# Optimization experiments

Hardware: AMD Instinct MI355X
Metric: run time of the kernel (lower is better)

Reference implementation:

```python
"""Two-layer hybrid decoder trunk (YOCO-style dual path).

Layer 0 (mixer A): macaron half SwiGLU -> [gated short-conv mixer | memory cross-attention]
  sharing one combined input projection and one output projection -> macaron half SwiGLU.
Shared K/V: RMSNorm + one projection of the residual stream after the last A layer,
  with partial rotary on keys, reused by every B layer.
Layer 1 (mixer B): macaron half SwiGLU -> [causal differential attention on the shared K/V |
  memory cross-attention] with one combined query projection and one output projection ->
  macaron half SwiGLU. Final RMSNorm.

Inputs: x (BATCH, SEQ, D_MODEL) f32, mem (BATCH, 256, D_MODEL) f32, positions (BATCH, SEQ) int32,
plus weights. Output: (BATCH, SEQ, D_MODEL).
"""
import math
import jax, jax.numpy as jnp
from jax import lax

D_MODEL = 1024
BATCH = 2
SEQ = 8192
DEPTH = 2

N_MEM = 256
MEM_HEADS = 4
MEM_HEAD_DIM = 64
MEM_WIDTH = MEM_HEADS * MEM_HEAD_DIM
MIX_WIDTH = D_MODEL - MEM_WIDTH
CONV_WIDTH = 3
DIFF_HEAD_DIM = 64
DIFF_HEADS = MIX_WIDTH // (2 * DIFF_HEAD_DIM)
ROT_DIM = DIFF_HEAD_DIM // 4
ROPE_THETA = 500000.0
D_FF = ((8 * D_MODEL // 3 + 255) // 256) * 256
Q_BLOCK = 128
N_A = DEPTH // 2
N_B = DEPTH - N_A
EPS = 1e-6
MAX_POS_OFFSET = 4096


def rmsnorm(x, g):
    xf = x.astype(jnp.float32)
    y = xf * lax.rsqrt(jnp.mean(xf * xf, axis=-1, keepdims=True) + EPS)
    return (y * g.astype(jnp.float32)).astype(x.dtype)


def swiglu(x, w1, w2):
    gate, up = jnp.split(x @ w1, 2, axis=-1)
    return (jax.nn.silu(gate) * up) @ w2


def rope_tables(positions):
    inv_freq = ROPE_THETA ** (-jnp.arange(0, ROT_DIM, 2, dtype=jnp.float32) / ROT_DIM)
    ang = positions.astype(jnp.float32)[..., None] * inv_freq
    return jnp.cos(ang), jnp.sin(ang)


def partial_rope(x, cos, sin):
    bshape = cos.shape[:2] + (1,) * (x.ndim - 3) + cos.shape[-1:]
    c = cos.reshape(bshape)
    s = sin.reshape(bshape)
    xf = x.astype(jnp.float32)
    x1 = xf[..., :ROT_DIM // 2]
    x2 = xf[..., ROT_DIM // 2:ROT_DIM]
    out = jnp.concatenate([x1 * c - x2 * s, x2 * c + x1 * s, xf[..., ROT_DIM:]], axis=-1)
    return out.astype(x.dtype)


def memory_kv(mem, g, w):
    kv = rmsnorm(mem, g) @ w
    k, v = jnp.split(kv, 2, axis=-1)
    shp = mem.shape[:2] + (MEM_HEADS, MEM_HEAD_DIM)
    return k.reshape(shp), v.reshape(shp)


def memory_attention(q, k, v):
    b, s, _ = q.shape
    qh = q.reshape(b, s, MEM_HEADS, MEM_HEAD_DIM)
    sc = jnp.einsum('bshd,bmhd->bhsm', qh, k, preferred_element_type=jnp.float32) * (MEM_HEAD_DIM ** -0.5)
    p = jax.nn.softmax(sc, axis=-1)
    o = jnp.einsum('bhsm,bmhd->bshd', p, v.astype(jnp.float32))
    return o.reshape(b, s, MEM_WIDTH).astype(q.dtype)


def causal_short_conv(x, w):
    return lax.conv_general_dilated(
        x, w[:, None, :].astype(x.dtype), window_strides=(1,),
        padding=[(CONV_WIDTH - 1, 0)], dimension_numbers=('NWC', 'WIO', 'NWC'),
        feature_group_count=x.shape[-1])


def differential_attention(q, k, v, lam):
    b, s = q.shape[:2]
    scale = DIFF_HEAD_DIM ** -0.5
    key_idx = jnp.arange(s)
    vf = v.astype(jnp.float32)

    def q_block(start):
        qb = lax.dynamic_slice_in_dim(q, start, Q_BLOCK, axis=1)
        sc = jnp.einsum('bqhcd,bkhcd->bhcqk', qb, k, preferred_element_type=jnp.float32) * scale
        causal = (start + jnp.arange(Q_BLOCK))[:, None] >= key_idx[None, :]
        p = jax.nn.softmax(jnp.where(causal, sc, -jnp.inf), axis=-1)
        a = p[:, :, 0] - lam * p[:, :, 1]
        return jnp.einsum('bhqk,bkhe->bqhe', a, vf)

    starts = jnp.arange(s // Q_BLOCK) * Q_BLOCK
    out = lax.map(q_block, starts)
    return jnp.moveaxis(out, 0, 1).reshape(b, s, DIFF_HEADS, 2 * DIFF_HEAD_DIM).astype(v.dtype)


def setup_inputs(seed: int = 0) -> dict:
    key = jax.random.key(seed)
    ks = jax.random.split(key, 24)
    f32 = jnp.float32

    def nrm(k, shape, fan_in):
        return jax.random.normal(k, shape, f32) * (fan_in ** -0.5)

    def gain(k, shape):
        return 1.0 + 0.02 * jax.random.normal(k, shape, f32)

    x = jax.random.normal(ks[0], (BATCH, SEQ, D_MODEL), f32)
    mem = jax.random.normal(ks[1], (BATCH, N_MEM, D_MODEL), f32)
    offsets = jax.random.randint(ks[2], (BATCH, 1), 0, MAX_POS_OFFSET, dtype=jnp.int32)
    positions = (offsets + jnp.arange(SEQ, dtype=jnp.int32)[None, :]).astype(jnp.int32)
    return {
        "x": x,
        "mem": mem,
        "positions": positions,
        "ffn_pre_norm": gain(ks[3], (DEPTH, D_MODEL)),
        "ffn_pre_w1": nrm(ks[4], (DEPTH, D_MODEL, 2 * D_FF), D_MODEL),
        "ffn_pre_w2": nrm(ks[5], (DEPTH, D_FF, D_MODEL), D_FF),
        "mix_norm": gain(ks[6], (DEPTH, D_MODEL)),
        "mem_norm": gain(ks[7], (DEPTH, D_MODEL)),
        "mem_w_kv": nrm(ks[8], (DEPTH, D_MODEL, 2 * MEM_WIDTH), D_MODEL),
        "a_w_in": nrm(ks[9], (N_A, D_MODEL, 3 * MIX_WIDTH + MEM_WIDTH), D_MODEL),
        "a_conv_w": nrm(ks[10], (N_A, CONV_WIDTH, MIX_WIDTH), CONV_WIDTH),
        "a_w_out": nrm(ks[11], (N_A, MIX_WIDTH + MEM_WIDTH, D_MODEL), MIX_WIDTH + MEM_WIDTH),
        "kv_norm": gain(ks[12], (D_MODEL,)),
        "kv_w": nrm(ks[13], (D_MODEL, 2 * MIX_WIDTH), D_MODEL),
        "b_w_q": nrm(ks[14], (N_B, D_MODEL, MIX_WIDTH + MEM_WIDTH), D_MODEL),
        "b_lambda": 0.1 * jax.random.normal(ks[15], (N_B, 4, DIFF_HEAD_DIM), f32),
        "b_subln": gain(ks[16], (N_B, 2 * DIFF_HEAD_DIM)),
        "b_w_out": nrm(ks[17], (N_B, MIX_WIDTH + MEM_WIDTH, D_MODEL), MIX_WIDTH + MEM_WIDTH),
        "ffn_post_norm": gain(ks[18], (DEPTH, D_MODEL)),
        "ffn_post_w1": nrm(ks[19], (DEPTH, D_MODEL, 2 * D_FF), D_MODEL),
        "ffn_post_w2": nrm(ks[20], (DEPTH, D_FF, D_MODEL), D_FF),
        "final_norm": gain(ks[21], (D_MODEL,)),
    }


def reference(x, mem, positions, ffn_pre_norm, ffn_pre_w1, ffn_pre_w2, mix_norm, mem_norm,
              mem_w_kv, a_w_in, a_conv_w, a_w_out, kv_norm, kv_w, b_w_q, b_lambda, b_subln,
              b_w_out, ffn_post_norm, ffn_post_w1, ffn_post_w2, final_norm):
    b, s, _ = x.shape
    cos, sin = rope_tables(positions)
    h = x
    k_sh = None
    v_sh = None
    for l in range(DEPTH):
        if l == N_A:
            kv = rmsnorm(h, kv_norm) @ kv_w
            k_sh = partial_rope(kv[..., :MIX_WIDTH].reshape(b, s, DIFF_HEADS, 2, DIFF_HEAD_DIM), cos, sin)
            v_sh = kv[..., MIX_WIDTH:].reshape(b, s, DIFF_HEADS, 2 * DIFF_HEAD_DIM)

        h = h + 0.5 * swiglu(rmsnorm(h, ffn_pre_norm[l]), ffn_pre_w1[l], ffn_pre_w2[l])

        mk, mv = memory_kv(mem, mem_norm[l], mem_w_kv[l])
        u = rmsnorm(h, mix_norm[l])
        if l < N_A:
            proj = u @ a_w_in[l]
            b_gate = proj[..., :MIX_WIDTH]
            c_gate = proj[..., MIX_WIDTH:2 * MIX_WIDTH]
            x_in = proj[..., 2 * MIX_WIDTH:3 * MIX_WIDTH]
            q_mem = proj[..., 3 * MIX_WIDTH:]
            y_main = b_gate * causal_short_conv(c_gate * x_in, a_conv_w[l])
            y_mem = memory_attention(q_mem, mk, mv)
            h = h + jnp.concatenate([y_main, y_mem], axis=-1) @ a_w_out[l]
        else:
            j = l - N_A
            lam_init = 0.8 - 0.6 * math.exp(-0.3 * l)
            proj = u @ b_w_q[j]
            q = partial_rope(proj[..., :MIX_WIDTH].reshape(b, s, DIFF_HEADS, 2, DIFF_HEAD_DIM), cos, sin)
            q_mem = proj[..., MIX_WIDTH:]
            lp = b_lambda[j].astype(jnp.float32)
            lam = jnp.exp(jnp.sum(lp[0] * lp[1])) - jnp.exp(jnp.sum(lp[2] * lp[3])) + lam_init
            o = differential_attention(q, k_sh, v_sh, lam)
            y_main = (rmsnorm(o, b_subln[j]) * (1.0 - lam_init)).reshape(b, s, MIX_WIDTH)
            y_mem = memory_attention(q_mem, mk, mv)
            h = h + jnp.concatenate([y_main, y_mem], axis=-1) @ b_w_out[j]

        h = h + 0.5 * swiglu(rmsnorm(h, ffn_post_norm[l]), ffn_post_w1[l], ffn_post_w2[l])
    return rmsnorm(h, final_norm)
```

## Files before the change

kernel.hip:

```cpp
#include <hip/hip_runtime.h>
#include <cstdio>
#include <cstdint>
namespace pg8 {
#define PG8_LAS __attribute__((address_space(3)))
typedef unsigned short bf16_t;
typedef short bf16x8 __attribute__((ext_vector_type(8)));
typedef float f32x4 __attribute__((ext_vector_type(4)));
typedef unsigned u32x4 __attribute__((ext_vector_type(4)));
constexpr int BM = 256, BK = 64, HALF = 128, HTB = HALF * BK * 2  , STAGE_BYTES = 8 * HTB, NXCD = 8, WGM = 8;

__host__ __device__ __forceinline__ int lds_byte(int r, int c) { const int st = (r >> 4) * 2 + (c >> 5), rr = r & 15, cc = c & 31, ob = rr * 64 + cc * 2; return st * 1024 + (ob ^ (((ob >> 9) & 1) << 5)); }
__host__ __device__ __forceinline__ void stage_rc(int b, int& R, int& C) { const int st = b / 1024, sb = b % 1024, swz = sb ^ (((sb >> 9) & 1) << 5); R = (st >> 1) * 16 + swz / 64; C = (st & 1) * 32 + (swz % 64) / 2; }
__host__ __device__ __forceinline__ int perm32(int rho) { const int n = rho >> 4, i = rho & 15; return 8 * (i >> 2) + 4 * n + (i & 3); }

struct Unit { int pm, pn; };
struct Gemm { const bf16_t* A; const bf16_t* Bt; int M, N, K; };

struct StaticOrder {
    int nM, nN, nwg, G, c;
    __host__ __device__ void init(int M, int N, int G_, int c_) { nM = M / BM; nN = N / BM; nwg = nM * nN; G = G_; c = c_; }
    __host__ __device__ bool next(int i, Unit& u) const {
        const long L = (long)i * G + c; if (L >= nwg) return false;
        int wgid = (int)L; { const int q = nwg / NXCD, r = nwg % NXCD, xcd = wgid % NXCD, off = wgid / NXCD; wgid = (xcd < r ? xcd * (q + 1) : r * (q + 1) + (xcd - r) * q) + off; }
        const int nig = WGM * nN, gid = wgid / nig, fm = gid * WGM, gsz = (nM - fm) < WGM ? (nM - fm) : WGM;
        u.pm = fm + ((wgid % nig) % gsz); u.pn = (wgid % nig) / gsz; return true;
    }
    __device__ __forceinline__ void a_ready(const Unit&) const {}
    __device__ __forceinline__ void done(const Unit&) const {}
};
typedef float f32x2 __attribute__((ext_vector_type(2))); typedef __bf16 bf16x2_t __attribute__((ext_vector_type(2)));
__device__ __forceinline__ unsigned cvt_pk_bf16(float lo, float hi) { const f32x2 v = {lo, hi}; const bf16x2_t b = __builtin_convertvector(v, bf16x2_t); return __builtin_bit_cast(unsigned, b); }
constexpr float RMS_EPS = 1e-6f;
__device__ __forceinline__ void prefetch_stats(float (&pre)[8], const float* ssq, const Unit& u, int wr, int fr, int fq) {
    const float* p = ssq + (size_t)(u.pm * BM + wr * 64 + fr) * 4 + fq;
#pragma unroll
    for (int ai = 0; ai < 2; ++ai)
#pragma unroll
        for (int m = 0; m < 4; ++m) pre[ai * 4 + m] = p[(size_t)(ai * HALF + m * 16) * 4];
}
__device__ __forceinline__ float row_rstd(float part) {
    float s = part; s += __shfl_xor(s, 16); s += __shfl_xor(s, 32);
    return __builtin_amdgcn_rsqf(s * (1.0f / 1024.0f) + RMS_EPS);
}
__device__ __forceinline__ float silu_mul(float g, float u) { return g * u * __builtin_amdgcn_rcpf(1.0f + __builtin_amdgcn_exp2f(-1.4426950408889634f * g)); }
__device__ __forceinline__ void store16_wt(void* p, const u32x4 v) { asm volatile("global_store_dwordx4 %0, %1, off sc1\n\ts_nop 1" :: "v"(p), "v"(v) : "memory"); }
__device__ __forceinline__ u32x4 pack8(const f32x4 v0, const f32x4 v1) { u32x4 w; w.x = cvt_pk_bf16(v0[0], v0[1]); w.y = cvt_pk_bf16(v0[2], v0[3]); w.z = cvt_pk_bf16(v1[0], v1[1]); w.w = cvt_pk_bf16(v1[2], v1[3]); return w; }

struct EpiSwiGLU {
    static constexpr bool PERM = true, AFTER_DRAIN = false;
    bf16_t* O; int ldc; const float* ssq; int npre; bf16_t* O2; int ld2; const float* cs;
    __device__ __forceinline__ void prefetch(float (&pre)[8], const Unit& u, int wr, int fr, int fq) const { prefetch_stats(pre, ssq, u, wr, fr, fq); }
    __device__ __forceinline__ void operator()(const f32x4 (&acc)[2][2][4][2], const Unit& u, int wr, int wc, int fr, int fq, const float (&pre)[8]) const {
        const int row0 = u.pm * BM + wr * 64 + fr;
        if (u.pn < npre) {
            const int col0 = u.pn * BM + wc * 32 + 8 * fq; const bool rot = (u.pn < 3) && ((wc & 1) == 0) && (fq < 2);
#pragma unroll
            for (int ai = 0; ai < 2; ++ai)
#pragma unroll
                for (int m = 0; m < 4; ++m) { const int row = row0 + ai * HALF + m * 16; const float rs = row_rstd(pre[ai * 4 + m]);
                    f32x4 c4 = (f32x4){1.f, 1.f, 1.f, 1.f}, s4 = (f32x4){0.f, 0.f, 0.f, 0.f};
                    if (rot) { c4 = *(const f32x4*)(cs + (size_t)row * 16 + 4 * fq); s4 = *(const f32x4*)(cs + (size_t)row * 16 + 8 + 4 * fq); }
#pragma unroll
                    for (int bj = 0; bj < 2; ++bj) { const f32x4 v0 = acc[ai][bj][m][0] * rs, v1 = acc[ai][bj][m][1] * rs; f32x4 o0, o1;
                        o0[0] = v0[0] * c4[0] - v0[1] * s4[0]; o0[1] = v0[1] * c4[0] + v0[0] * s4[0]; o0[2] = v0[2] * c4[1] - v0[3] * s4[1]; o0[3] = v0[3] * c4[1] + v0[2] * s4[1];
                        o1[0] = v1[0] * c4[2] - v1[1] * s4[2]; o1[1] = v1[1] * c4[2] + v1[0] * s4[2]; o1[2] = v1[2] * c4[3] - v1[3] * s4[3]; o1[3] = v1[3] * c4[3] + v1[2] * s4[3];
                        store16_wt(O2 + (size_t)row * ld2 + col0 + bj * HALF, pack8(o0, o1)); } }
            return;
        }
        const int col0 = (u.pn - npre) * HALF + wc * 32 + 8 * fq;
#pragma unroll
        for (int ai = 0; ai < 2; ++ai)
#pragma unroll
            for (int m = 0; m < 4; ++m) { const int row = row0 + ai * HALF + m * 16; const float rs = row_rstd(pre[ai * 4 + m]), nt = rs * -1.4426950408889634f;
                f32x4 o[2];
#pragma unroll
                for (int n = 0; n < 2; ++n) { const f32x4 g = acc[ai][0][m][n], uu = acc[ai][1][m][n]; const f32x4 t = g * nt; f32x4 e;
                    e[0] = __builtin_amdgcn_exp2f(t[0]); e[1] = __builtin_amdgcn_exp2f(t[1]); e[2] = __builtin_amdgcn_exp2f(t[2]); e[3] = __builtin_amdgcn_exp2f(t[3]);
                    const f32x4 d = e + 1.0f; f32x4 r;
                    r[0] = __builtin_amdgcn_rcpf(d[0]); r[1] = __builtin_amdgcn_rcpf(d[1]); r[2] = __builtin_amdgcn_rcpf(d[2]); r[3] = __builtin_amdgcn_rcpf(d[3]);
                    o[n] = ((g * rs) * r) * (uu * rs); }
                store16_wt(O + (size_t)row * ldc + col0, pack8(o[0], o[1])); }
    }
};
__device__ __forceinline__ float bfl(unsigned w) { return __builtin_bit_cast(float, w << 16); }
__device__ __forceinline__ float bfh(unsigned w) { return __builtin_bit_cast(float, w & 0xffff0000u); }
struct EpiRes {
    static constexpr bool PERM = true, AFTER_DRAIN = false;
    bf16_t* hb; float* ssq; float scale; PG8_LAS float* red;
    __device__ __forceinline__ void prefetch(float (&pre)[8], const Unit&, int, int, int) const {}
    __device__ __forceinline__ void operator()(const f32x4 (&acc)[2][2][4][2], const Unit& u, int wr, int wc, int fr, int fq, const float (&pre)[8]) const {
        const int rl0 = wr * 64 + fr, row0 = u.pm * BM + rl0, col0 = u.pn * BM + wc * 32 + 8 * fq;
#pragma unroll
        for (int ai = 0; ai < 2; ++ai)
#pragma unroll
            for (int m = 0; m < 4; ++m) { const int row = row0 + ai * HALF + m * 16; bf16_t* p = hb + (size_t)row * 1024 + col0; float ss = 0.f;
#pragma unroll
                for (int bj = 0; bj < 2; ++bj) { const u32x4 w = *(const u32x4*)(p + bj * HALF);
                    const f32x4 b0 = (f32x4){bfl(w.x), bfh(w.x), bfl(w.y), bfh(w.y)}, b1 = (f32x4){bfl(w.z), bfh(w.z), bfl(w.w), bfh(w.w)};
                    const f32x4 o0 = b0 + acc[ai][bj][m][0] * scale, o1 = b1 + acc[ai][bj][m][1] * scale;
                    store16_wt(p + bj * HALF, pack8(o0, o1));
                    const f32x4 q = o0 * o0 + o1 * o1; ss += (q[0] + q[1]) + (q[2] + q[3]); }
                ss += __shfl_xor(ss, 16); ss += __shfl_xor(ss, 32);
                if (fq == 0) red[(rl0 + ai * HALF + m * 16) * 4 + wc] = ss; }
        asm volatile("s_waitcnt lgkmcnt(0)" ::: "memory"); __builtin_amdgcn_s_barrier(); asm volatile("" ::: "memory");
        const int tid = (wr * 4 + wc) * 64 + fq * 16 + fr;
        if (tid < BM) { const f32x4 v = *(const PG8_LAS f32x4*)(red + tid * 4); ssq[(size_t)(u.pm * BM + tid) * 4 + u.pn] = (v[0] + v[1]) + (v[2] + v[3]); }
        asm volatile("s_waitcnt lgkmcnt(0)" ::: "memory"); __builtin_amdgcn_s_barrier(); asm volatile("" ::: "memory");
    }
};
struct EpiScale {
    static constexpr bool PERM = true, AFTER_DRAIN = false;
    bf16_t* O; int ldc; const float* ssq;
    __device__ __forceinline__ void prefetch(float (&pre)[8], const Unit& u, int wr, int fr, int fq) const { prefetch_stats(pre, ssq, u, wr, fr, fq); }
    __device__ __forceinline__ void operator()(const f32x4 (&acc)[2][2][4][2], const Unit& u, int wr, int wc, int fr, int fq, const float (&pre)[8]) const {
        const int row0 = u.pm * BM + wr * 64 + fr, col0 = u.pn * BM + wc * 32 + 8 * fq;
#pragma unroll
        for (int ai = 0; ai < 2; ++ai)
#pragma unroll
            for (int m = 0; m < 4; ++m) { const int row = row0 + ai * HALF + m * 16; const float rs = row_rstd(pre[ai * 4 + m]);
#pragma unroll
                for (int bj = 0; bj < 2; ++bj) store16_wt(O + (size_t)row * ldc + col0 + bj * HALF, pack8(acc[ai][bj][m][0] * rs, acc[ai][bj][m][1] * rs)); }
    }
};
struct EpiRope {
    static constexpr bool PERM = true, AFTER_DRAIN = false;
    bf16_t* O; int ldc; const float* ssq; const float* cs; float rscale;
    __device__ __forceinline__ void prefetch(float (&pre)[8], const Unit& u, int wr, int fr, int fq) const { prefetch_stats(pre, ssq, u, wr, fr, fq); }
    __device__ __forceinline__ void operator()(const f32x4 (&acc)[2][2][4][2], const Unit& u, int wr, int wc, int fr, int fq, const float (&pre)[8]) const {
        const int row0 = u.pm * BM + wr * 64 + fr, col0 = u.pn * BM + wc * 32 + 8 * fq;
        const bool ropet = u.pn < 3, rot = ropet && ((wc & 1) == 0) && (fq < 2);
        const float sc = ropet ? rscale : 1.0f;
#pragma unroll
        for (int ai = 0; ai < 2; ++ai)
#pragma unroll
            for (int m = 0; m < 4; ++m) { const int row = row0 + ai * HALF + m * 16; const float rs = row_rstd(pre[ai * 4 + m]) * sc;
                f32x4 c4 = (f32x4){1.f, 1.f, 1.f, 1.f}, s4 = (f32x4){0.f, 0.f, 0.f, 0.f};
                if (rot) { c4 = *(const f32x4*)(cs + (size_t)row * 16 + 4 * fq); s4 = *(const f32x4*)(cs + (size_t)row * 16 + 8 + 4 * fq); }
#pragma unroll
                for (int bj = 0; bj < 2; ++bj) { const f32x4 v0 = acc[ai][bj][m][0] * rs, v1 = acc[ai][bj][m][1] * rs; f32x4 o0, o1;
                    o0[0] = v0[0] * c4[0] - v0[1] * s4[0]; o0[1] = v0[1] * c4[0] + v0[0] * s4[0]; o0[2] = v0[2] * c4[1] - v0[3] * s4[1]; o0[3] = v0[3] * c4[1] + v0[2] * s4[1];
                    o1[0] = v1[0] * c4[2] - v1[1] * s4[2]; o1[1] = v1[1] * c4[2] + v1[0] * s4[2]; o1[2] = v1[2] * c4[3] - v1[3] * s4[3]; o1[3] = v1[3] * c4[3] + v1[2] * s4[3];
                    store16_wt(O + (size_t)row * ldc + col0 + bj * HALF, pack8(o0, o1)); } }
    }
};

template <class Epi, class Sched, bool ALIGN_EPI = false, bool SP2 = false>
__device__ __forceinline__ void gemm_phase(PG8_LAS unsigned char* lds, const Gemm g, const Sched& S, const Epi& E) {
    int tid_ = threadIdx.x; asm volatile("" : "+v"(tid_));
    const int tid = tid_, wid = __builtin_amdgcn_readfirstlane(tid >> 6), lane = tid & 63, wr = wid >> 2, wc = wid & 3, fr = lane & 15, fq = lane >> 4;
    const int K = g.K, nt = K / BK;
    unsigned voffA[2], voffB[2];
#pragma unroll
    for (int i = 0; i < 2; ++i) { int R, C; stage_rc(tid * 16 + i * 8192, R, C); const int Rb = Epi::PERM ? ((R & ~31) + perm32(R & 31)) : R;
        voffA[i] = (unsigned)(R * K + C) * 2u; voffB[i] = (unsigned)(Rb * K + C) * 2u; }
    const size_t kstep = (size_t)(BK * 2);
    const size_t hstep = (size_t)HALF * K * 2;
    const size_t tstep = 2 * hstep;
    const unsigned ldsw = (unsigned)wid * 1024u;
    const int aoff = lds_byte(wr * 64 + fr, fq * 8), boff = lds_byte(wc * 32 + fr, fq * 8);
#define PG8_SA(b, h) (((b) * 2 + (h)) * HTB)
#define PG8_SB(b, h) ((4 + (b) * 2 + (h)) * HTB)
#define PG8_STAGE(bufoff, gbase, voff) do { _Pragma("unroll") for (int _i = 0; _i < 2; ++_i) \
        __builtin_amdgcn_global_load_lds((const unsigned*)((const char*)(gbase) + (voff)[_i]), (PG8_LAS unsigned*)(lds + (bufoff) + ldsw + _i * 8192), 16, 0, 0); } while (0)
#define PG8_LDA(dst, b, h) do { _Pragma("unroll") for (int m = 0; m < 4; ++m) _Pragma("unroll") for (int k = 0; k < 2; ++k) dst[m][k] = *(const PG8_LAS bf16x8*)(lds + PG8_SA(b, h) + aoff + m * 2048 + k * 1024); } while (0)
#define PG8_LDB(dst, b, h) do { _Pragma("unroll") for (int n = 0; n < 2; ++n) _Pragma("unroll") for (int k = 0; k < 2; ++k) dst[n][k] = *(const PG8_LAS bf16x8*)(lds + PG8_SB(b, h) + boff + n * 2048 + k * 1024); } while (0)
#define PG8_MMA(ai, bj, At, Bt) do { __builtin_amdgcn_s_setprio(1); _Pragma("unroll") for (int m = 0; m < 4; ++m) _Pragma("unroll") for (int n = 0; n < 2; ++n) _Pragma("unroll") for (int k = 0; k < 2; ++k) \
        acc[ai][bj][m][n] = __builtin_amdgcn_mfma_f32_16x16x32_bf16(Bt[n][k], At[m][k], acc[ai][bj][m][n], 0, 0, 0); __builtin_amdgcn_s_setprio(0); } while (0)
#define PG8_WAIT_V(n) asm volatile("s_waitcnt vmcnt(" #n ")" ::: "memory")
#define PG8_WAIT_L(n) asm volatile("s_waitcnt lgkmcnt(" #n ")" ::: "memory")
#define PG8_BAR __builtin_amdgcn_s_barrier()
#define PG8_SCHED __builtin_amdgcn_sched_barrier(0)
    Unit cur, nxt; int ui = 0;
    if (!S.next(0, cur)) return;
    f32x4 acc[2][2][4][2];
#pragma unroll
    for (int a = 0; a < 2; ++a)
#pragma unroll
        for (int b = 0; b < 2; ++b)
#pragma unroll
            for (int m = 0; m < 4; ++m)
#pragma unroll
                for (int n = 0; n < 2; ++n) acc[a][b][m][n] = (f32x4){0.f, 0.f, 0.f, 0.f};
    bf16x8 At[4][2], B0[2][2], B1[2][2]; float pre[8] = {0.f, 0.f, 0.f, 0.f, 0.f, 0.f, 0.f, 0.f};
    const char* cA = (const char*)g.A + (size_t)cur.pm * tstep; const char* cB = (const char*)g.Bt + (size_t)cur.pn * tstep;
    S.a_ready(cur);
    E.prefetch(pre, cur, wr, fr, fq);
    if constexpr (SP2) {
        PG8_STAGE(PG8_SB(0, 0), cB, voffB); PG8_STAGE(PG8_SB(0, 1), cB + hstep, voffB); PG8_STAGE(PG8_SA(0, 0), cA, voffA); PG8_STAGE(PG8_SA(0, 1), cA + hstep, voffA);
        if (wr == 1) PG8_BAR;
        PG8_WAIT_V(2); PG8_BAR;
        PG8_STAGE(PG8_SB(1, 0), cB + kstep, voffB); PG8_STAGE(PG8_SA(1, 0), cA + kstep, voffA); PG8_STAGE(PG8_SB(1, 1), cB + hstep + kstep, voffB);
        PG8_WAIT_V(6); PG8_BAR;
    } else {
        PG8_STAGE(PG8_SB(0, 0), cB, voffB); PG8_STAGE(PG8_SA(0, 0), cA, voffA); PG8_STAGE(PG8_SB(0, 1), cB + hstep, voffB); PG8_STAGE(PG8_SA(0, 1), cA + hstep, voffA);
        if (wr == 1) PG8_BAR;
        PG8_WAIT_V(4); PG8_BAR;
        PG8_STAGE(PG8_SB(1, 0), cB + kstep, voffB); PG8_STAGE(PG8_SA(1, 0), cA + kstep, voffA); PG8_STAGE(PG8_SB(1, 1), cB + hstep + kstep, voffB);
        PG8_WAIT_V(6); PG8_BAR;
    }
    for (;;) {
        const bool has_next = S.next(ui + 1, nxt);
        const char* nA = has_next ? (const char*)g.A + (size_t)nxt.pm * tstep : cA; const char* nB = has_next ? (const char*)g.Bt + (size_t)nxt.pn * tstep : cB;
        for (int t = 0; t < nt; t += 2) {
            const bool last = (t == nt - 2);
            const char* a1 = cA + (size_t)(t + 1) * kstep;
            const char* a2 = last ? nA : cA + (size_t)(t + 2) * kstep; const char* b2 = last ? nB : cB + (size_t)(t + 2) * kstep;
            const char* a3 = a2 + kstep; const char* b3 = b2 + kstep;
            if (last && has_next) S.a_ready(nxt);
            if constexpr (SP2) {
            PG8_LDB(B0, 0, 0); PG8_LDB(B1, 0, 1); PG8_SCHED; PG8_LDA(At, 0, 0); PG8_STAGE(PG8_SA(1, 1), a1 + hstep, voffA);
            PG8_WAIT_V(8); PG8_WAIT_L(0); PG8_BAR; PG8_MMA(0, 0, At, B0); PG8_MMA(0, 1, At, B1); PG8_BAR; PG8_SCHED;
            PG8_LDA(At, 0, 1); PG8_STAGE(PG8_SB(0, 0), b2, voffB); PG8_STAGE(PG8_SB(0, 1), b2 + hstep, voffB); PG8_STAGE(PG8_SA(0, 0), a2, voffA);
            PG8_WAIT_V(8); PG8_WAIT_L(0); PG8_BAR; PG8_MMA(1, 0, At, B0); PG8_MMA(1, 1, At, B1); PG8_BAR; PG8_SCHED;
            PG8_LDB(B0, 1, 0); PG8_LDB(B1, 1, 1); PG8_SCHED; PG8_LDA(At, 1, 0); PG8_STAGE(PG8_SA(0, 1), a2 + hstep, voffA);
            PG8_WAIT_V(8); PG8_WAIT_L(0); PG8_BAR; PG8_MMA(0, 0, At, B0); PG8_MMA(0, 1, At, B1); PG8_BAR; PG8_SCHED;
            PG8_LDA(At, 1, 1); PG8_STAGE(PG8_SB(1, 0), b3, voffB); PG8_STAGE(PG8_SB(1, 1), b3 + hstep, voffB); PG8_STAGE(PG8_SA(1, 0), a3, voffA);
            PG8_WAIT_V(8); PG8_WAIT_L(0); PG8_BAR; PG8_MMA(1, 0, At, B0); PG8_MMA(1, 1, At, B1); PG8_BAR; PG8_SCHED;
            } else {
            PG8_LDB(B0, 0, 0); PG8_SCHED; PG8_LDA(At, 0, 0); PG8_STAGE(PG8_SA(1, 1), a1 + hstep, voffA);
            PG8_WAIT_L(8); PG8_BAR; PG8_WAIT_L(0); PG8_MMA(0, 0, At, B0); PG8_BAR; PG8_SCHED;
            PG8_LDB(B1, 0, 1); PG8_STAGE(PG8_SB(0, 0), b2, voffB);
            PG8_BAR; PG8_WAIT_L(0); PG8_MMA(0, 1, At, B1); PG8_BAR;
            PG8_LDA(At, 0, 1); PG8_STAGE(PG8_SA(0, 0), a2, voffA);
            PG8_BAR; PG8_WAIT_L(0); PG8_MMA(1, 0, At, B0); PG8_BAR; PG8_SCHED;
            PG8_STAGE(PG8_SB(0, 1), b2 + hstep, voffB);
            PG8_WAIT_V(6); PG8_BAR; PG8_MMA(1, 1, At, B1); PG8_BAR;
            PG8_LDB(B0, 1, 0); PG8_SCHED; PG8_LDA(At, 1, 0); PG8_STAGE(PG8_SA(0, 1), a2 + hstep, voffA);
            PG8_WAIT_L(8); PG8_BAR; PG8_WAIT_L(0); PG8_MMA(0, 0, At, B0); PG8_BAR; PG8_SCHED;
            PG8_LDB(B1, 1, 1); PG8_STAGE(PG8_SB(1, 0), b3, voffB);
            PG8_BAR; PG8_WAIT_L(0); PG8_MMA(0, 1, At, B1); PG8_BAR;
            PG8_LDA(At, 1, 1); PG8_STAGE(PG8_SA(1, 0), a3, voffA);
            PG8_BAR; PG8_WAIT_L(0); PG8_MMA(1, 0, At, B0); PG8_BAR; PG8_SCHED;
            PG8_STAGE(PG8_SB(1, 1), b3 + hstep, voffB);
            PG8_WAIT_V(6); PG8_BAR; PG8_MMA(1, 1, At, B1); PG8_BAR;
            }
        }
        if constexpr (ALIGN_EPI) { if (wr == 0) PG8_BAR; }
        if constexpr (!Epi::AFTER_DRAIN) { E(acc, cur, wr, wc, fr, fq, pre); S.done(cur); if (has_next) E.prefetch(pre, nxt, wr, fr, fq); }
        if (!has_next) break;
#pragma unroll
        for (int a = 0; a < 2; ++a)
#pragma unroll
            for (int b = 0; b < 2; ++b)
#pragma unroll
                for (int m = 0; m < 4; ++m)
#pragma unroll
                    for (int n = 0; n < 2; ++n) acc[a][b][m][n] = (f32x4){0.f, 0.f, 0.f, 0.f};
        cur = nxt; cA = nA; cB = nB; ++ui;
        if constexpr (ALIGN_EPI) { if (wr == 1) PG8_BAR; }
    }
    PG8_WAIT_V(0);
    if constexpr (!ALIGN_EPI) { if (wr == 0) PG8_BAR; }
    PG8_BAR;
    if constexpr (Epi::AFTER_DRAIN) { E.fused(acc, cur, wr, wc, fr, fq, lds, wid, lane); S.done(cur); }
#undef PG8_SA
#undef PG8_SB
#undef PG8_STAGE
#undef PG8_LDA
#undef PG8_LDB
#undef PG8_MMA
#undef PG8_WAIT_V
#undef PG8_WAIT_L
#undef PG8_BAR
#undef PG8_SCHED
}
}
#include <hip/hip_bf16.h>
#include <cmath>
namespace attn_body {
using bf16=__hip_bfloat16;
using bf16x8=__attribute__((ext_vector_type(8)))short;
using s16x4=__attribute__((ext_vector_type(4)))short;
using f32x16=__attribute__((ext_vector_type(16)))float;
using u32x4=__attribute__((ext_vector_type(4)))unsigned;
constexpr int BATCH=2,SEQ=8192,D=64;
constexpr int PQ=1024,PK=1536,PV=1536,PO=768;
constexpr int NW=8,QBLK=32,QB=QBLK*NW,KVBLK=64,NQB=SEQ/QB;
constexpr int ATTN_UNIT_ROWS=QB;
__device__ __forceinline__ int crow(int r,int hi){return (r&3)+8*(r>>2)+4*hi;}
#define SBAR() __builtin_amdgcn_sched_barrier(0)
__device__ __forceinline__ void cmask(f32x16&p0,f32x16&p1,int jb,int qrel,int hi){
  const float NEG=-INFINITY; int kb=64*jb+4*hi;
  #pragma unroll
  for(int r=0;r<16;++r){int kv=kb+(r&3)+8*(r>>2); if(kv>qrel)p0[r]=NEG; if(kv+32>qrel)p1[r]=NEG;}
}

constexpr int NSLOT=3, SLOTB=8192;
constexpr int LDS_K=0, LDS_V=NSLOT*SLOTB, LDS_WS=LDS_V+NSLOT*2*SLOTB, LDS_OST=LDS_WS+NW*64*4, LDS_BYTES=LDS_OST+NW*8192;
constexpr float C2=0.125f*1.4426950408889634f;
__device__ __forceinline__ void glds16(const void*gsrc,unsigned lds_dst){unsigned keep;
  asm volatile("s_mov_b32 %0, m0\n\ts_mov_b32 m0, %2\n\ts_nop 0\n\tglobal_load_lds_dwordx4 %1, off\n\ts_mov_b32 m0, %0":"=&s"(keep):"v"(gsrc),"s"(lds_dst):"memory");}
__device__ __forceinline__ float max3f(float a,float b,float c){float r;asm("v_max3_f32 %0, %1, %2, %3":"=v"(r):"v"(a),"v"(b),"v"(c));return r;}
__device__ __forceinline__ float max2f(float a,float b){float r;asm("v_max_f32_e32 %0, %1, %2":"=v"(r):"v"(a),"v"(b));return r;}
__device__ __forceinline__ float fadd_s(float a,float b){float r;asm("v_add_f32_e32 %0, %1, %2":"=v"(r):"v"(a),"v"(b));return r;}
__device__ __forceinline__ float fsub_s(float a,float b){float r;asm("v_sub_f32_e32 %0, %1, %2":"=v"(r):"v"(a),"v"(b));return r;}
typedef float f32x2_t __attribute__((ext_vector_type(2))); typedef __bf16 bf16x2_t __attribute__((ext_vector_type(2)));
__device__ __forceinline__ unsigned cvtpk_s(float lo,float hi){f32x2_t v={lo,hi};bf16x2_t b=__builtin_convertvector(v,bf16x2_t);return __builtin_bit_cast(unsigned,b);}
#define WAIT_BAR(N) asm volatile("s_waitcnt vmcnt(" #N ") lgkmcnt(0)\n\ts_barrier":::"memory")

__device__ __forceinline__ void qkt(f32x16&p0,f32x16&p1,const char*Kslot,const bf16x8*qr,int r32,int hi){
  const char*kb=Kslot+hi*1024+r32*16; const f32x16 z=f32x16{};
  #pragma unroll
  for(int d0=0;d0<4;++d0){
    const bf16x8 b0=*reinterpret_cast<const bf16x8*>(kb+d0*2048);
    const bf16x8 b1=*reinterpret_cast<const bf16x8*>(kb+d0*2048+512);
    if(d0==0){p0=__builtin_amdgcn_mfma_f32_32x32x16_bf16(b0,qr[0],z,0,0,0);p1=__builtin_amdgcn_mfma_f32_32x32x16_bf16(b1,qr[0],z,0,0,0);}
    else{p0=__builtin_amdgcn_mfma_f32_32x32x16_bf16(b0,qr[d0],p0,0,0,0);p1=__builtin_amdgcn_mfma_f32_32x32x16_bf16(b1,qr[d0],p1,0,0,0);}}
}
typedef __attribute__((address_space(3))) const char* lds_cptr;
typedef short v4i16_t __attribute__((ext_vector_type(4)));
__device__ __forceinline__ void kload8(bf16x8*kf,lds_cptr kp){
  kf[0]=*(const __attribute__((address_space(3))) bf16x8*)(kp);      kf[1]=*(const __attribute__((address_space(3))) bf16x8*)(kp+512);
  kf[2]=*(const __attribute__((address_space(3))) bf16x8*)(kp+2048); kf[3]=*(const __attribute__((address_space(3))) bf16x8*)(kp+2560);
  kf[4]=*(const __attribute__((address_space(3))) bf16x8*)(kp+4096); kf[5]=*(const __attribute__((address_space(3))) bf16x8*)(kp+4608);
  kf[6]=*(const __attribute__((address_space(3))) bf16x8*)(kp+6144); kf[7]=*(const __attribute__((address_space(3))) bf16x8*)(kp+6656);
}
__device__ __forceinline__ void kload2(bf16x8*kf,lds_cptr kp,int j){ kf[2*j]=*(const __attribute__((address_space(3))) bf16x8*)(kp+j*2048); kf[2*j+1]=*(const __attribute__((address_space(3))) bf16x8*)(kp+j*2048+512); }
__device__ __forceinline__ s16x4 vtr(lds_cptr p){ return __builtin_bit_cast(s16x4,__builtin_amdgcn_ds_read_tr16_b64_v4i16((__attribute__((address_space(3))) v4i16_t*)p)); }
__device__ __forceinline__ float rowmax(const f32x16&p0,const f32x16&p1){
  float a=max3f(p0[0],p0[1],p1[0]),b=max3f(p0[2],p0[3],p1[1]);a=max3f(a,p1[2],p1[3]);
  #pragma unroll
  for(int r=4;r<16;r+=4){a=max3f(a,p0[r],p0[r+1]);b=max3f(b,p0[r+2],p0[r+3]);a=max3f(a,p1[r],p1[r+1]);b=max3f(b,p1[r+2],p1[r+3]);}
  const float m=max2f(a,b);
  auto rr=__builtin_amdgcn_permlane32_swap(__float_as_uint(m),__float_as_uint(m),false,false);
  return max2f(__uint_as_float(rr[0]),__uint_as_float(rr[1]));
}
__device__ __forceinline__ void pv(f32x16*o,int vb,bf16x8 pa0,bf16x8 pa1,bf16x8 pa2,bf16x8 pa3){
  #pragma unroll
  for(int d0=0;d0<4;++d0){s16x4 lo[4],hi[4];
    #pragma unroll
    for(int ks=0;ks<4;++ks){
      asm volatile("ds_read_b64_tr_b16 %0,%1 offset:%c2":"=&v"(lo[ks]):"v"(vb),"i"(d0*4096+ks*1024):"memory");
      asm volatile("ds_read_b64_tr_b16 %0,%1 offset:%c2":"=&v"(hi[ks]):"v"(vb),"i"(d0*4096+ks*1024+512):"memory");}
    asm volatile("s_waitcnt lgkmcnt(0)":::"memory");SBAR();
    #define PK(k) (bf16x8){lo[k][0],lo[k][1],lo[k][2],lo[k][3],hi[k][0],hi[k][1],hi[k][2],hi[k][3]}
    o[d0]=__builtin_amdgcn_mfma_f32_32x32x16_bf16(pa0,PK(0),o[d0],0,0,0);
    o[d0]=__builtin_amdgcn_mfma_f32_32x32x16_bf16(pa1,PK(1),o[d0],0,0,0);
    o[d0]=__builtin_amdgcn_mfma_f32_32x32x16_bf16(pa2,PK(2),o[d0],0,0,0);
    o[d0]=__builtin_amdgcn_mfma_f32_32x32x16_bf16(pa3,PK(3),o[d0],0,0,0);
    #undef PK
  }
}

#ifndef ATTN_STORE16
#define ATTN_STORE16(p,v) asm volatile("global_store_dwordx4 %0, %1, off sc1\n\ts_nop 1"::"v"(p),"v"(v):"memory")
#endif
template<int THRL,bool FAST> __device__ __forceinline__ bool attn_unit(int qb,const bf16*Qb,const bf16*__restrict__ Kb,const bf16*__restrict__ Vb,bf16*Ob,char*shm){
  int tid_=threadIdx.x; asm volatile("":"+v"(tid_)); const int tid=tid_,lane=tid&63,r32=lane&31,hi=lane>>5; const int wid=__builtin_amdgcn_readfirstlane(tid>>6);
  const int q0=qb*QB;
  const bf16*Qw=Qb+(long)(q0+wid*QBLK)*PQ;
  const bf16*Kh=Kb,*Vh=Vb;
  const unsigned lds0=(unsigned)(uintptr_t)shm;
  float*wsf=(float*)(shm+LDS_WS)+wid*64;
  const bf16*ksrc=Kh+(long)lane*PK+wid*8;
  const bf16*vsrc=Vh+(long)(16*(wid&3)+(lane>>2))*PV+(wid>>2)*32+(lane&3)*8;
  const unsigned kdst=lds0+LDS_K+wid*1024, vdst=lds0+LDS_V+wid*1024;
  #define DMA_K(t,slot) glds16(ksrc+(long)(t)*KVBLK*PK,(unsigned)__builtin_amdgcn_readfirstlane(kdst+(slot)))
  #define DMA_V(t,slot) do{ glds16(vsrc+(long)(t)*KVBLK*PV,(unsigned)__builtin_amdgcn_readfirstlane(vdst+2*(slot))); glds16(vsrc+64+(long)(t)*KVBLK*PV,(unsigned)__builtin_amdgcn_readfirstlane(vdst+2*(slot)+8192)); }while(0)
  const int vb0=(int)(lds0+LDS_V)+((lane>>4)&1)*32+(lane&3)*8+(4*hi+((lane&15)>>2))*64;
  const char*Kbase=shm+LDS_K; bf16x8 kf[8];
  const lds_cptr shm3=(lds_cptr)shm; const lds_cptr kp0=shm3+LDS_K+hi*1024+r32*16; const lds_cptr vp0=shm3+LDS_V+((lane>>4)&1)*32+(lane&3)*8+(4*hi+((lane&15)>>2))*64;
  const int NT=(q0+QB)/KVBLK;
  DMA_K(0,0);DMA_V(0,0);DMA_K(1,SLOTB);
  bf16x8 qr[4];
  #pragma unroll
  for(int d0=0;d0<4;++d0)qr[d0]=*reinterpret_cast<const bf16x8*>(&Qw[(long)r32*PQ+d0*16+hi*8]);
  float mhat=0.f,l_reg=0.f;f32x16 o[4];o[0]=f32x16{};o[1]=f32x16{};o[2]=f32x16{};o[3]=f32x16{};
  const int qrel=wid*QBLK+r32;
  #define CMASK(P0,P1,t) do{int jb_=(t)-(NT-4); if(jb_>=0)cmask(P0,P1,jb_,qrel,hi);}while(0)
  bool resc=false;
  #define START(P0,P1) do{ if constexpr(FAST){ _Pragma("unroll") for(int r=0;r<16;++r){P0[r]=__builtin_amdgcn_exp2f(P0[r]);P1[r]=__builtin_amdgcn_exp2f(P1[r]);} } else { const float rm=rowmax(P0,P1); resc=false; mhat=rm; \
    _Pragma("unroll") for(int r=0;r<16;++r){P0[r]=__builtin_amdgcn_exp2f(fsub_s(P0[r],rm));P1[r]=__builtin_amdgcn_exp2f(fsub_s(P1[r],rm));} } }while(0)
  #define RESC() do{ if(!FAST && resc){ asm volatile("s_waitcnt lgkmcnt(0)":::"memory"); \
      _Pragma("unroll") for(int d_=0;d_<4;++d_) _Pragma("unroll") for(int r=0;r<16;++r)o[d_][r]*=wsf[crow(r,hi)]; } }while(0)
  f32x16 pA0,pA1,pB0,pB1;
  int sl_prev=0,sl_cur=0,sl_next=SLOTB;
  #define ROT() do{sl_prev=sl_cur;sl_cur=sl_next;sl_next=(sl_next==(NSLOT-1)*SLOTB)?0:sl_next+SLOTB;}while(0)
  DMA_K(2,2*SLOTB);
  WAIT_BAR(4);
  qkt(pA0,pA1,Kbase,qr,r32,hi);asm volatile("s_nop 15\n\ts_nop 7":"+v"(pA0),"+v"(pA1));CMASK(pA0,pA1,0);
  START(pA0,pA1);
  WAIT_BAR(0);
  DMA_K(3,0);DMA_V(1,SLOTB);
  ROT();
  kload8(kf,kp0+sl_cur);
  WAIT_BAR(3);
  s16x4 vlo[4],vhi[4]; u32x4 pw0,pw1,pw2,pw3;
  #define PKW(P,B) cvtpk_s(P[B],P[B+1])
  #define PAF(k) __builtin_bit_cast(bf16x8,pw##k)
  #define VFR(i) (bf16x8){vlo[i][0],vlo[i][1],vlo[i][2],vlo[i][3],vhi[i][0],vhi[i][1],vhi[i][2],vhi[i][3]}
  #define PIN(x) asm volatile("":"+v"(x))
  #define MX3(a,b,c) __builtin_fmaxf(__builtin_fmaxf((a),(b)),(c))
  #define GAPA(MF,A0,A1,A2,A3,W0,W1,PW) do{ MF; sacc+=A0; sacc+=A1; sacc+=A2; sacc+=A3; PIN(sacc); W0; W1; PIN(PW); SBAR(); }while(0)
  #define EX(v) __builtin_amdgcn_exp2f(v)
  #define VOFF(m) (((((m)&1)+2*((m)>>3))*4096)+((((m)>>1)&3)*1024))
  #define VRD(m) do{ vlo[(m)&3]=vtr(vp_+VOFF(m)); vhi[(m)&3]=vtr(vp_+VOFF(m)+512); }while(0)
  #define GAPB(MF,RD,X,B) do{ MF; RD; if constexpr(FAST){ X[B]=EX(X[B]); X[B+1]=EX(X[B+1]); } else { X[B]=EX(X[B]-mhat); X[B+1]=EX(X[B+1]-mhat); } PIN(X); SBAR(); }while(0)
  #define NORD do{}while(0)
  #define KRD(G,j) do{ if(G){ kload2(kf,kp0+sl_next,j); SBAR(); } }while(0)
  #define PVM(db,k,f) o[db]=__builtin_amdgcn_mfma_f32_32x32x16_bf16(PAF(k),VFR(f),o[db],0,0,0)
  #define STEP(C0,C1,P0,P1,t,GK,GV,GL) do{ SBAR(); \
    const lds_cptr vp_=vp0+2*sl_prev; const f32x16 z_=f32x16{}; \
    float sacc=(P0[0]+P0[1]); \
    GAPA(C0=__builtin_amdgcn_mfma_f32_32x32x16_bf16(kf[0],qr[0],z_,0,0,0), P0[2],P0[3],P0[4],P0[5],     pw0[0]=PKW(P0,0), pw0[1]=PKW(P0,2), pw0); \
    GAPA(C1=__builtin_amdgcn_mfma_f32_32x32x16_bf16(kf[1],qr[0],z_,0,0,0), P0[6],P0[7],P0[8],P0[9],     pw0[2]=PKW(P0,4), pw0[3]=PKW(P0,6), pw0); \
    GAPA(C0=__builtin_amdgcn_mfma_f32_32x32x16_bf16(kf[2],qr[1],C0,0,0,0),   P0[10],P0[11],P0[12],P0[13], pw1[0]=PKW(P0,8), pw1[1]=PKW(P0,10), pw1); \
    GAPA(C1=__builtin_amdgcn_mfma_f32_32x32x16_bf16(kf[3],qr[1],C1,0,0,0),   P0[14],P0[15],P1[0],P1[1],   pw1[2]=PKW(P0,12),pw1[3]=PKW(P0,14), pw1); \
    VRD(0); SBAR(); GAPA(C0=__builtin_amdgcn_mfma_f32_32x32x16_bf16(kf[4],qr[2],C0,0,0,0),   P1[2],P1[3],P1[4],P1[5],     pw2[0]=PKW(P1,0), pw2[1]=PKW(P1,2), pw2); \
    VRD(1); SBAR(); GAPA(C1=__builtin_amdgcn_mfma_f32_32x32x16_bf16(kf[5],qr[2],C1,0,0,0),   P1[6],P1[7],P1[8],P1[9],     pw2[2]=PKW(P1,4), pw2[3]=PKW(P1,6), pw2); \
    VRD(2); SBAR(); GAPA(C0=__builtin_amdgcn_mfma_f32_32x32x16_bf16(kf[6],qr[3],C0,0,0,0),   P1[10],P1[11],P1[12],P1[13], pw3[0]=PKW(P1,8), pw3[1]=PKW(P1,10), pw3); \
    VRD(3); SBAR(); GAPA(C1=__builtin_amdgcn_mfma_f32_32x32x16_bf16(kf[7],qr[3],C1,0,0,0),   P1[14],P1[15],0.f,0.f,       pw3[2]=PKW(P1,12),pw3[3]=PKW(P1,14), pw3); \
    l_reg+=sacc; \
    if(GK){DMA_K((t)+3,sl_cur);} if(GV){DMA_V((t)+1,sl_next);} \
    CMASK(C0,C1,t); \
        if constexpr(!FAST) { float a=MX3(C0[0],C0[1],C1[0]),b=MX3(C0[2],C0[3],C1[1]); a=MX3(a,C1[2],C1[3]); \
      _Pragma("unroll") for(int r=4;r<16;r+=4){a=MX3(a,C0[r],C0[r+1]);b=MX3(b,C0[r+2],C0[r+3]);a=MX3(a,C1[r],C1[r+1]);b=MX3(b,C1[r+2],C1[r+3]);} \
      float rm=__builtin_fmaxf(a,b); { auto rr=__builtin_amdgcn_permlane32_swap(__float_as_uint(rm),__float_as_uint(rm),false,false); rm=__builtin_fmaxf(__uint_as_float(rr[0]),__uint_as_float(rr[1])); } \
      resc=false; rm-=mhat; \
      if(__builtin_expect(__any(rm>(float)THRL),0)){ const float dl=__builtin_fmaxf(rm,0.f); mhat+=dl; \
        const float f=__builtin_amdgcn_exp2f(-dl); l_reg*=f; if(hi==0)wsf[r32]=f; resc=true; } } \
    SBAR(); \
    GAPB(PVM(0,0,0), VRD(4), C0,0); \
    GAPB(PVM(1,0,1), VRD(5), C0,2); \
    GAPB(PVM(0,1,2), VRD(6), C0,4); \
    GAPB(PVM(1,1,3), VRD(7), C0,6); \
    KRD(GL,0); GAPB(PVM(0,2,0), VRD(8), C0,8); \
    GAPB(PVM(1,2,1), VRD(9), C0,10); \
    KRD(GL,1); GAPB(PVM(0,3,2), VRD(10), C0,12); \
    GAPB(PVM(1,3,3), VRD(11), C0,14); \
    KRD(GL,2); GAPB(PVM(2,0,0), VRD(12), C1,0); \
    GAPB(PVM(3,0,1), VRD(13), C1,2); \
    KRD(GL,3); GAPB(PVM(2,1,2), VRD(14), C1,4); \
    GAPB(PVM(3,1,3), VRD(15), C1,6); \
    GAPB(PVM(2,2,0), NORD, C1,8); \
    GAPB(PVM(3,2,1), NORD, C1,10); \
    GAPB(PVM(2,3,2), NORD, C1,12); \
    GAPB(PVM(3,3,3), NORD, C1,14); \
    }while(0)
  int t=1;
  #undef CMASK
  #define CMASK(P0,P1,t) do{}while(0)
  for(;t+5<NT;t+=2){
    STEP(pB0,pB1,pA0,pA1,t,true,true,true);     WAIT_BAR(3); RESC(); ROT();
    STEP(pA0,pA1,pB0,pB1,t+1,true,true,true);   WAIT_BAR(3); RESC(); ROT();
  }
  #undef CMASK
  #define CMASK(P0,P1,t) do{int jb_=(t)-(NT-4); if(jb_>=0)cmask(P0,P1,jb_,qrel,hi);}while(0)
  #define ENDW(tt) do{ if((tt)+3<NT){WAIT_BAR(3);} else if((tt)+2<NT){WAIT_BAR(2);} else {WAIT_BAR(0);} }while(0)
  for(;t+1<NT;t+=2){
    STEP(pB0,pB1,pA0,pA1,t,(t+3<NT),(t+1<NT),(t+1<NT));       ENDW(t);   RESC(); ROT();
    STEP(pA0,pA1,pB0,pB1,t+1,(t+4<NT),(t+2<NT),(t+2<NT));     ENDW(t+1); RESC(); ROT();
  }
  STEP(pB0,pB1,pA0,pA1,NT-1,false,false,false); RESC();
  { float sacc=pB0[0]+pB0[1]; _Pragma("unroll") for(int r=2;r<16;++r)sacc+=pB0[r]; _Pragma("unroll") for(int r=0;r<16;++r)sacc+=pB1[r]; l_reg+=sacc;
    pw0=(u32x4){PKW(pB0,0),PKW(pB0,2),PKW(pB0,4),PKW(pB0,6)};pw1=(u32x4){PKW(pB0,8),PKW(pB0,10),PKW(pB0,12),PKW(pB0,14)};pw2=(u32x4){PKW(pB1,0),PKW(pB1,2),PKW(pB1,4),PKW(pB1,6)};pw3=(u32x4){PKW(pB1,8),PKW(pB1,10),PKW(pB1,12),PKW(pB1,14)};
    SBAR(); pv(o,vb0+2*sl_cur,PAF(0),PAF(1),PAF(2),PAF(3)); }
  #undef PKW
  #undef PAF
  #undef VFR
  #undef PIN
  #undef MX3
  #undef GAPA
  #undef GAPB
  #undef NORD
  #undef PVM
  #undef VOFF
  #undef EX
  #undef VRD
  #undef KRD
  #undef STEP
  #undef ENDW
  {auto rr=__builtin_amdgcn_permlane32_swap(__float_as_uint(l_reg),__float_as_uint(l_reg),false,false);l_reg=__uint_as_float(rr[0])+__uint_as_float(rr[1]);}
  if(hi==0)wsf[32+r32]=l_reg;asm volatile("s_waitcnt lgkmcnt(0)":::"memory");
  float rli[16];
  #pragma unroll
  for(int r=0;r<16;++r)rli[r]=__builtin_amdgcn_rcpf(wsf[32+crow(r,hi)]);
  bf16*Ow=Ob+(long)(q0+wid*QBLK)*PO;
  { bf16*stg=(bf16*)(shm+LDS_OST)+wid*4096;
    #pragma unroll
    for(int r=0;r<16;++r){const int orow=crow(r,hi);
      #pragma unroll
      for(int d0=0;d0<4;++d0)stg[orow*128+d0*32+r32]=__float2bfloat16(o[d0][r]*rli[r]);}
    asm volatile("s_waitcnt lgkmcnt(0)":::"memory");
    #pragma unroll
    for(int i=0;i<8;++i){const int row=i*4+(lane>>4),ch=lane&15; const u32x4 v=*(const u32x4*)(stg+row*128+ch*8); ATTN_STORE16(Ow+(long)row*PO+ch*8,v);} }
  bool bad=false;
  if constexpr(FAST){ int* flg=(int*)(shm+LDS_WS); asm volatile("s_waitcnt lgkmcnt(0)\n\ts_barrier":::"memory");
    if(tid==0)flg[0]=0; asm volatile("s_waitcnt lgkmcnt(0)\n\ts_barrier":::"memory");
    if(__any(!(l_reg>0x1p-60f&&l_reg<0x1p60f))&&lane==0)flg[0]=1; asm volatile("s_waitcnt lgkmcnt(0)\n\ts_barrier":::"memory");
    bad=flg[0]!=0; }
  asm volatile("s_waitcnt lgkmcnt(0)\n\ts_barrier":::"memory");
  #undef DMA_K
  #undef DMA_V
  #undef CMASK
  #undef START
  #undef RESC
  #undef ROT
  return bad;
}
template<bool LATE> __device__ __forceinline__ bool attn_unit_fast(int qb,const bf16*Qb,const bf16*__restrict__ Kb,const bf16*__restrict__ Vb,bf16*Ob,char*shm){
  int tid_=threadIdx.x; asm volatile("":"+v"(tid_)); const int tid=tid_,lane=tid&63,r32=lane&31,hi=lane>>5; const int wid=__builtin_amdgcn_readfirstlane(tid>>6);
  constexpr int FK=0, FV=4*SLOTB, FWS=FV+4*2*SLOTB, FOST=0;
  const int q0=qb*QB;
  const bf16*Qw=Qb+(long)(q0+wid*QBLK)*PQ;
  const unsigned lds0=(unsigned)(uintptr_t)shm;
  float*wsf=(float*)(shm+FWS)+wid*64;
  const bf16*ksrc=Kb+(long)lane*PK+wid*8;
  const bf16*vsrc=Vb+(long)(16*(wid&3)+(lane>>2))*PV+(wid>>2)*32+(lane&3)*8;
  const unsigned kdst=lds0+FK+wid*1024, vdst=lds0+FV+wid*1024;
  #define KSL(t) (((t)&3)*SLOTB)
  #define RFL(x) ((unsigned)__builtin_amdgcn_readfirstlane(x))
  #define DMA_K(t) glds16(ksrc+(long)(t)*KVBLK*PK,RFL(kdst+KSL(t)))
  #define DMA_V(t) do{ glds16(vsrc+(long)(t)*KVBLK*PV,RFL(vdst+2*KSL(t))); glds16(vsrc+64+(long)(t)*KVBLK*PV,RFL(vdst+2*KSL(t)+8192)); }while(0)
  const int vb0=(int)(lds0+FV)+((lane>>4)&1)*32+(lane&3)*8+(4*hi+((lane&15)>>2))*64;
  bf16x8 kf[8];
  const lds_cptr shm3=(lds_cptr)shm; const lds_cptr kp0=shm3+FK+hi*1024+r32*16; const lds_cptr vp0=shm3+FV+((lane>>4)&1)*32+(lane&3)*8+(4*hi+((lane&15)>>2))*64;
  const int NT=(q0+QB)/KVBLK;
  DMA_K(0);DMA_V(0);DMA_K(1);
  bf16x8 qr[4];
  #pragma unroll
  for(int d0=0;d0<4;++d0)qr[d0]=*reinterpret_cast<const bf16x8*>(&Qw[(long)r32*PQ+d0*16+hi*8]);
  float l_reg=0.f;f32x16 o[4];o[0]=f32x16{};o[1]=f32x16{};o[2]=f32x16{};o[3]=f32x16{};
  const int qrel=wid*QBLK+r32;
  #define CMASK(P0,P1,t) do{int jb_=(t)-(NT-4); if(jb_>=0)cmask(P0,P1,jb_,qrel,hi);}while(0)
  f32x16 pA0,pA1,pB0,pB1;
  DMA_K(2);
  WAIT_BAR(4);
  qkt(pA0,pA1,shm+FK,qr,r32,hi);asm volatile("s_nop 15\n\ts_nop 7":"+v"(pA0),"+v"(pA1));CMASK(pA0,pA1,0);
  _Pragma("unroll") for(int r=0;r<16;++r){pA0[r]=__builtin_amdgcn_exp2f(pA0[r]);pA1[r]=__builtin_amdgcn_exp2f(pA1[r]);}
  WAIT_BAR(0);
  DMA_K(3);DMA_V(1);
  kload8(kf,kp0+KSL(1));
  WAIT_BAR(3);
  s16x4 vlo[4],vhi[4]; u32x4 pw0,pw1,pw2,pw3;
  #define PKW(P,B) cvtpk_s(P[B],P[B+1])
  #define PAF(k) __builtin_bit_cast(bf16x8,pw##k)
  #define VFR(i) (bf16x8){vlo[i][0],vlo[i][1],vlo[i][2],vlo[i][3],vhi[i][0],vhi[i][1],vhi[i][2],vhi[i][3]}
  #define PIN(x) asm volatile("":"+v"(x))
  #define GAPA(MF,A0,A1,A2,A3,W0,W1,PW) do{ MF; sacc+=A0; sacc+=A1; sacc+=A2; sacc+=A3; PIN(sacc); W0; W1; PIN(PW); SBAR(); }while(0)
  #define EX(v) __builtin_amdgcn_exp2f(v)
  #define VOFF(m) (((((m)&1)+2*((m)>>3))*4096)+((((m)>>1)&3)*1024))
  #define VRD(m) do{ vlo[(m)&3]=vtr(vp_+VOFF(m)); vhi[(m)&3]=vtr(vp_+VOFF(m)+512); }while(0)
  #define GAPB(MF,RD,X,B) do{ MF; RD; X[B]=EX(X[B]); X[B+1]=EX(X[B+1]); PIN(X); SBAR(); }while(0)
  #define NORD do{}while(0)
  #define KRD(G,j,t) do{ if(G){ kload2(kf,kp0+KSL((t)+1),j); SBAR(); } }while(0)
  #define PVM(db,k,f) o[db]=__builtin_amdgcn_mfma_f32_32x32x16_bf16(PAF(k),VFR(f),o[db],0,0,0)
  #define PHA(C0,C1,P0,P1,t) do{ SBAR(); \
    const lds_cptr vp_=vp0+2*KSL((t)-1); const f32x16 z_=f32x16{}; \
    float sacc=(P0[0]+P0[1]); \
    GAPA(C0=__builtin_amdgcn_mfma_f32_32x32x16_bf16(kf[0],qr[0],z_,0,0,0), P0[2],P0[3],P0[4],P0[5],     pw0[0]=PKW(P0,0), pw0[1]=PKW(P0,2), pw0); \
    GAPA(C1=__builtin_amdgcn_mfma_f32_32x32x16_bf16(kf[1],qr[0],z_,0,0,0), P0[6],P0[7],P0[8],P0[9],     pw0[2]=PKW(P0,4), pw0[3]=PKW(P0,6), pw0); \
    GAPA(C0=__builtin_amdgcn_mfma_f32_32x32x16_bf16(kf[2],qr[1],C0,0,0,0),   P0[10],P0[11],P0[12],P0[13], pw1[0]=PKW(P0,8), pw1[1]=PKW(P0,10), pw1); \
    GAPA(C1=__builtin_amdgcn_mfma_f32_32x32x16_bf16(kf[3],qr[1],C1,0,0,0),   P0[14],P0[15],P1[0],P1[1],   pw1[2]=PKW(P0,12),pw1[3]=PKW(P0,14), pw1); \
    VRD(0); SBAR(); GAPA(C0=__builtin_amdgcn_mfma_f32_32x32x16_bf16(kf[4],qr[2],C0,0,0,0),   P1[2],P1[3],P1[4],P1[5],     pw2[0]=PKW(P1,0), pw2[1]=PKW(P1,2), pw2); \
    VRD(1); SBAR(); GAPA(C1=__builtin_amdgcn_mfma_f32_32x32x16_bf16(kf[5],qr[2],C1,0,0,0),   P1[6],P1[7],P1[8],P1[9],     pw2[2]=PKW(P1,4), pw2[3]=PKW(P1,6), pw2); \
    VRD(2); SBAR(); GAPA(C0=__builtin_amdgcn_mfma_f32_32x32x16_bf16(kf[6],qr[3],C0,0,0,0),   P1[10],P1[11],P1[12],P1[13], pw3[0]=PKW(P1,8), pw3[1]=PKW(P1,10), pw3); \
    VRD(3); SBAR(); GAPA(C1=__builtin_amdgcn_mfma_f32_32x32x16_bf16(kf[7],qr[3],C1,0,0,0),   P1[14],P1[15],0.f,0.f,       pw3[2]=PKW(P1,12),pw3[3]=PKW(P1,14), pw3); \
    l_reg+=sacc; SBAR(); }while(0)
  #define DMAI(t,GK,GV) do{ if(GK){DMA_K((t)+3);} if(GV){DMA_V((t)+1);} }while(0)
  #define PHB(C0,C1,t,GL) do{ SBAR(); CMASKB(C0,C1,t); \
    const lds_cptr vp_=vp0+2*KSL((t)-1); \
    GAPB(PVM(0,0,0), VRD(4), C0,0); \
    GAPB(PVM(1,0,1), VRD(5), C0,2); \
    GAPB(PVM(0,1,2), VRD(6), C0,4); \
    GAPB(PVM(1,1,3), VRD(7), C0,6); \
    KRD(GL,0,t); GAPB(PVM(0,2,0), VRD(8), C0,8); \
    GAPB(PVM(1,2,1), VRD(9), C0,10); \
    KRD(GL,1,t); GAPB(PVM(0,3,2), VRD(10), C0,12); \
    GAPB(PVM(1,3,3), VRD(11), C0,14); \
    KRD(GL,2,t); GAPB(PVM(2,0,0), VRD(12), C1,0); \
    GAPB(PVM(3,0,1), VRD(13), C1,2); \
    KRD(GL,3,t); GAPB(PVM(2,1,2), VRD(14), C1,4); \
    GAPB(PVM(3,1,3), VRD(15), C1,6); \
    GAPB(PVM(2,2,0), NORD, C1,8); \
    GAPB(PVM(3,2,1), NORD, C1,10); \
    GAPB(PVM(2,3,2), NORD, C1,12); \
    GAPB(PVM(3,3,3), NORD, C1,14); \
    }while(0)
  #define ENDW(tt) do{ if((tt)+3<NT){WAIT_BAR(3);} else if((tt)+2<NT){WAIT_BAR(2);} else {WAIT_BAR(0);} }while(0)
  if constexpr(!LATE){
    int t=1;
    #define CMASKB(P0,P1,t) do{}while(0)
    for(;t+5<NT;t+=2){
      PHA(pB0,pB1,pA0,pA1,t);   DMAI(t,true,true);   PHB(pB0,pB1,t,true);   WAIT_BAR(3);
      PHA(pA0,pA1,pB0,pB1,t+1); DMAI(t+1,true,true); PHB(pA0,pA1,t+1,true); WAIT_BAR(3);
    }
    #undef CMASKB
    #define CMASKB(P0,P1,t) CMASK(P0,P1,t)
    for(;t+1<NT;t+=2){
      PHA(pB0,pB1,pA0,pA1,t);   DMAI(t,(t+3<NT),(t+1<NT));   PHB(pB0,pB1,t,(t+1<NT));   ENDW(t);
      PHA(pA0,pA1,pB0,pB1,t+1); DMAI(t+1,(t+4<NT),(t+2<NT)); PHB(pA0,pA1,t+1,(t+2<NT)); ENDW(t+1);
    }
    PHA(pB0,pB1,pA0,pA1,NT-1); PHB(pB0,pB1,NT-1,false);
    #undef CMASKB
  } else {
    DMAI(1,(4<NT),(2<NT)); PHA(pB0,pB1,pA0,pA1,1); ENDW(1);
    int t=2;
    #define CMASKB(P0,P1,t) do{}while(0)
    for(;t+4<NT;t+=2){
      PHB(pB0,pB1,t-1,true); DMAI(t,true,true);   PHA(pA0,pA1,pB0,pB1,t);   WAIT_BAR(3);
      PHB(pA0,pA1,t,true);   DMAI(t+1,true,true); PHA(pB0,pB1,pA0,pA1,t+1); WAIT_BAR(3);
    }
    #undef CMASKB
    #define CMASKB(P0,P1,t) CMASK(P0,P1,t)
    for(;t+1<NT;t+=2){
      PHB(pB0,pB1,t-1,true);     DMAI(t,(t+3<NT),(t+1<NT));   PHA(pA0,pA1,pB0,pB1,t);   ENDW(t);
      PHB(pA0,pA1,t,(t+1<NT));   DMAI(t+1,(t+4<NT),(t+2<NT)); PHA(pB0,pB1,pA0,pA1,t+1); if(t+2<NT){ENDW(t+1);}
    }
    PHB(pB0,pB1,NT-1,false);
    #undef CMASKB
  }
  { float sacc=pB0[0]+pB0[1]; _Pragma("unroll") for(int r=2;r<16;++r)sacc+=pB0[r]; _Pragma("unroll") for(int r=0;r<16;++r)sacc+=pB1[r]; l_reg+=sacc;
    pw0=(u32x4){PKW(pB0,0),PKW(pB0,2),PKW(pB0,4),PKW(pB0,6)};pw1=(u32x4){PKW(pB0,8),PKW(pB0,10),PKW(pB0,12),PKW(pB0,14)};pw2=(u32x4){PKW(pB1,0),PKW(pB1,2),PKW(pB1,4),PKW(pB1,6)};pw3=(u32x4){PKW(pB1,8),PKW(pB1,10),PKW(pB1,12),PKW(pB1,14)};
    SBAR(); pv(o,vb0+2*KSL(NT-1),PAF(0),PAF(1),PAF(2),PAF(3)); }
  #undef PKW
  #undef PAF
  #undef VFR
  #undef PIN
  #undef GAPA
  #undef GAPB
  #undef NORD
  #undef PVM
  #undef VOFF
  #undef EX
  #undef VRD
  #undef KRD
  #undef PHA
  #undef PHB
  #undef DMAI
  #undef ENDW
  asm volatile("s_waitcnt lgkmcnt(0)\n\ts_barrier":::"memory");
  {auto rr=__builtin_amdgcn_permlane32_swap(__float_as_uint(l_reg),__float_as_uint(l_reg),false,false);l_reg=__uint_as_float(rr[0])+__uint_as_float(rr[1]);}
  if(hi==0)wsf[32+r32]=l_reg;asm volatile("s_waitcnt lgkmcnt(0)":::"memory");
  float rli[16];
  #pragma unroll
  for(int r=0;r<16;++r)rli[r]=__builtin_amdgcn_rcpf(wsf[32+crow(r,hi)]);
  bf16*Ow=Ob+(long)(q0+wid*QBLK)*PO;
  { bf16*stg=(bf16*)(shm+FOST)+wid*4096;
    #pragma unroll
    for(int r=0;r<16;++r){const int orow=crow(r,hi);
      #pragma unroll
      for(int d0=0;d0<4;++d0)stg[orow*128+d0*32+r32]=__float2bfloat16(o[d0][r]*rli[r]);}
    asm volatile("s_waitcnt lgkmcnt(0)":::"memory");
    #pragma unroll
    for(int i=0;i<8;++i){const int row=i*4+(lane>>4),ch=lane&15; const u32x4 v=*(const u32x4*)(stg+row*128+ch*8); ATTN_STORE16(Ow+(long)row*PO+ch*8,v);} }
  bool bad=false;
  { int* flg=(int*)(shm+FWS); asm volatile("s_waitcnt lgkmcnt(0)\n\ts_barrier":::"memory");
    if(tid==0)flg[0]=0; asm volatile("s_waitcnt lgkmcnt(0)\n\ts_barrier":::"memory");
    if(__any(!(l_reg>0x1p-60f&&l_reg<0x1p60f))&&lane==0)flg[0]=1; asm volatile("s_waitcnt lgkmcnt(0)\n\ts_barrier":::"memory");
    bad=flg[0]!=0; }
  asm volatile("s_waitcnt lgkmcnt(0)\n\ts_barrier":::"memory");
  #undef DMA_K
  #undef DMA_V
  #undef KSL
  #undef RFL
  #undef CMASK
  return bad;
}
constexpr int ATTN_LDS_BYTES=LDS_BYTES;
template<int THRL=8> __device__ __forceinline__ void attn_phase(char*lds,const bf16*Q,const bf16*K,const bf16*V,bf16*O,int vcu,int G){
  const int nun=(G==256)?3:(24*32+G-1)/G;
  for(int i=0;i<nun;++i){
    int vh,qb;
    if(G==256){ const int x=vcu>>5,j=vcu&31; vh=3*x+i; qb=(i==0)?j:(i==1)?((j<16)?j+16:j-16):((j<16)?31-2*j:62-2*j); }
    else { const int u=vcu+i*G; if(u>=24*32)break; vh=u>>5; qb=u&31; }
    const int b=vh/12,r=vh%12,h=r>>1,c=r&1;
    const long rb=(long)b*SEQ;
    const bool late=__builtin_amdgcn_readfirstlane((int)(threadIdx.x>>8))!=0;
    const bf16*Qp=Q+rb*PQ+h*128+c*64,*Kp=K+rb*PK+h*128+c*64,*Vp=V+rb*PV+h*128; bf16*Op=O+((long)c*BATCH*SEQ+rb)*PO+h*128;
    bool bad; if(late) bad=attn_unit_fast<true>(qb,Qp,Kp,Vp,Op,lds); else bad=attn_unit_fast<false>(qb,Qp,Kp,Vp,Op,lds);
    if(bad)
      attn_unit<THRL,false>(qb,Q+rb*PQ+h*128+c*64,K+rb*PK+h*128+c*64,V+rb*PV+h*128,O+((long)c*BATCH*SEQ+rb)*PO+h*128,lds);
  }
}
#undef SBAR
#undef WAIT_BAR
}
#include <hip/hip_cooperative_groups.h>
namespace cg = cooperative_groups;
#define GAS __attribute__((address_space(1)))
#define LAS __attribute__((address_space(3)))
typedef unsigned short bf16;
typedef unsigned v4u __attribute__((ext_vector_type(4)));
typedef unsigned v2u __attribute__((ext_vector_type(2)));
typedef float f32x4 __attribute__((ext_vector_type(4)));
typedef float f32x16 __attribute__((ext_vector_type(16)));
typedef short bf16x8 __attribute__((ext_vector_type(8)));
typedef short s16x4 __attribute__((ext_vector_type(4)));
#define LDS_WAIT() asm volatile("s_waitcnt lgkmcnt(0)" ::: "memory")

constexpr int NWAVES = 8, NTHR = 512;
constexpr int BATCH = 2, SEQ = 8192, T = BATCH * SEQ, D = 1024, FF = 2816, MIX = 768, NMEM = 256;
constexpr int PROJW = 3 * MIX + 256;
constexpr float EPS = 1e-6f;
constexpr float LAM_INIT = 0.35550906759096934f;
constexpr float C2 = 0.125f * 1.4426950408889634f;
constexpr size_t MiB = 1u << 20;
constexpr size_t WS_CTL = 0, WS_SSQ = 1 * MiB, WS_CS = 2 * MiB, WS_MEMB = 3 * MiB, WS_MEMKV = 4 * MiB, WS_SSQM = 5 * MiB, WS_W = 6 * MiB, WS_HB = 88 * MiB, WS_ACT = 120 * MiB, WS_KV = 208 * MiB, WS_END = 256 * MiB;
constexpr size_t WS_OB = 152 * MiB;
constexpr size_t W1_SZ = (size_t)2 * FF * D, W2_SZ = (size_t)D * FF;
constexpr size_t WO_W1_0 = 0, WO_W1_1 = W1_SZ, WO_KV = 2 * W1_SZ, WO_W1_2 = WO_KV + (size_t)1536 * D, WO_W1_3 = WO_W1_2 + W1_SZ, WO_W2 = WO_W1_3 + W1_SZ,
                 WO_AIN = WO_W2 + 4 * W2_SZ, WO_AOUT = WO_AIN + (size_t)PROJW * D, WO_Q = WO_AOUT + (size_t)D * D, WO_BOUT = WO_Q + (size_t)D * D, WO_MKV = WO_BOUT + (size_t)D * D, WO_END = WO_MKV + (size_t)2 * 512 * D;
static_assert(WO_END * 2 == 82 * MiB, "weights fill [6, 88) MiB");
constexpr int LDS_BYTES = 147456;

enum { K_PREP = 0, K_SWIGLU = 1, K_RES = 2, K_SCALE = 3, K_ROPE = 4, K_MIXA = 5, K_ATTN = 6, K_COMB = 7, K_FINAL = 8 };
struct Step { int kind, sync_after, M, N, K, ldc; float scale; int pad; int coff, tskip; const void* A; const void* Bt; void* p0; void* p1; void* p2; void* p3; };
constexpr int MAX_STEPS = 40;
struct Args { Step steps[MAX_STEPS]; const void* in[22]; float* out; unsigned char* ws; int lo, hi; };

__device__ __forceinline__ float bf_lo(unsigned w) { return __builtin_bit_cast(float, w << 16); }
__device__ __forceinline__ float bf_hi(unsigned w) { return __builtin_bit_cast(float, w & 0xffff0000u); }
__device__ __forceinline__ unsigned pk2(float lo, float hi) { return pg8::cvt_pk_bf16(lo, hi); }
__device__ __forceinline__ void st16_wt(void* p, const v4u v) { asm volatile("global_store_dwordx4 %0, %1, off sc1\n\ts_nop 1" :: "v"(p), "v"(v) : "memory"); }
__device__ __forceinline__ float wave_sum(float v) {
#pragma unroll
    for (int o = 1; o < 64; o <<= 1) v += __shfl_xor(v, o);
    return v;
}

struct WJob { const float* W; const float* gain; bf16* Wt; int K, N, mode; };
__device__ __forceinline__ void transpose_item(const WJob& J, LAS float* scr, int item, int lane) {
    const int nblk = J.N / 32, kb = item / nblk, nb = item % nblk, k0 = 64 * kb, n0d = 32 * nb;
    int n0s = n0d; bool perm = false;
    if (J.mode == 1) { const int pn = n0d >> 8, j = n0d & 255; n0s = (j < 128) ? (128 * pn + j) : (FF + 128 * pn + (j - 128)); }
    if (J.mode == 2) perm = (n0d < MIX) && ((n0d & 63) == 0);
    const int c = lane & 7;
    f32x4 g0 = (f32x4){1.f, 1.f, 1.f, 1.f}, g1 = g0;
    if (J.gain) { g0 = *(const f32x4*)(J.gain + k0 + 8 * c); g1 = *(const f32x4*)(J.gain + k0 + 8 * c + 4); }
    const float* src = J.W + (size_t)(k0 + (lane >> 5)) * J.N + n0s + (lane & 31);
    float v[32];
#pragma unroll
    for (int i = 0; i < 32; ++i) v[i] = __builtin_nontemporal_load(src + (size_t)(2 * i) * J.N);
#pragma unroll
    for (int i = 0; i < 32; ++i) scr[(2 * i + (lane >> 5)) * 33 + (lane & 31)] = v[i];
    LDS_WAIT(); asm volatile("" ::: "memory");
#pragma unroll
    for (int j = 0; j < 4; ++j) { const int n = (lane >> 3) + 8 * j; const int ns = (perm && n < 16) ? ((n & 1) ? 8 + (n >> 1) : (n >> 1)) : n;
        const LAS float* s = scr + (8 * c) * 33 + ns;
        v4u o; o.x = pk2(s[0 * 33] * g0[0], s[1 * 33] * g0[1]); o.y = pk2(s[2 * 33] * g0[2], s[3 * 33] * g0[3]); o.z = pk2(s[4 * 33] * g1[0], s[5 * 33] * g1[1]); o.w = pk2(s[6 * 33] * g1[2], s[7 * 33] * g1[3]);
        st16_wt(J.Wt + (size_t)(n0d + n) * J.K + k0 + 8 * c, o); }
    LDS_WAIT(); asm volatile("" ::: "memory");
}
__device__ __forceinline__ void row_to_bf16(const float* xrow, bf16* orow, float* ssqrow, int lane) {
    const f32x4* xr = (const f32x4*)xrow + 2 * lane; f32x4 v[4]; float s = 0.f;
#pragma unroll
    for (int j = 0; j < 4; ++j) { v[j] = __builtin_nontemporal_load(xr + (j & 1) + 128 * (j >> 1)); s += (v[j][0] * v[j][0] + v[j][1] * v[j][1]) + (v[j][2] * v[j][2] + v[j][3] * v[j][3]); }
    s = wave_sum(s);
#pragma unroll
    for (int h = 0; h < 2; ++h) { v4u w; w.x = pk2(v[2 * h][0], v[2 * h][1]); w.y = pk2(v[2 * h][2], v[2 * h][3]); w.z = pk2(v[2 * h + 1][0], v[2 * h + 1][1]); w.w = pk2(v[2 * h + 1][2], v[2 * h + 1][3]);
        st16_wt(orow + 8 * lane + 512 * h, w); }
    if (lane < 4) ssqrow[lane] = (lane == 0) ? s : 0.f;
}
typedef const __attribute__((address_space(4))) Args* ArgsP;
constexpr int I_W1 = (D / 64) * (2 * FF / 32), I_W2 = (FF / 64) * (D / 32), I_AIN = (D / 64) * (PROJW / 32), I_SQ = (D / 64) * (D / 32), I_KV = (D / 64) * (1536 / 32), I_MKV = (D / 64) * (512 / 32);
__device__ __forceinline__ int job_items(int j) { return j < 4 ? I_W1 : j < 8 ? I_W2 : j == 8 ? I_AIN : j == 10 ? I_KV : j < 13 ? I_SQ : j < 15 ? I_MKV : 0; }
__device__ __forceinline__ void convert_chunk(ArgsP ap, LAS float* scr, int gw, int NGW, int lane, int chunk) {
    typedef const float* cfp_t; const __attribute__((address_space(4))) cfp_t* in = (const __attribute__((address_space(4))) cfp_t*)ap->in;
    bf16* WB = (bf16*)(ap->ws + WS_W);
    const unsigned packed = chunk == 0 ? 0xED40u : chunk == 1 ? 0xA198u : chunk == 2 ? 0xCB25u : 0xF736u;
    const int j0 = packed & 15, j1 = (packed >> 4) & 15, j2 = (packed >> 8) & 15, j3 = (packed >> 12) & 15;
    const int n0 = job_items(j0), n1 = job_items(j1), n2 = job_items(j2), n3 = job_items(j3), total = n0 + n1 + n2 + n3;
    for (int it = gw; it < total; it += NGW) {
        int r = it, j = j0;
        if (r >= n0) { r -= n0; j = j1; if (r >= n1) { r -= n1; j = j2; if (r >= n2) { r -= n2; j = j3; } } }
        WJob J;
        if (j < 4) { const int l = j >> 1, post = j & 1;
            J.W = in[post ? 19 : 4] + (size_t)l * D * 2 * FF; J.gain = in[post ? 18 : 3] + l * D; J.Wt = WB + (j == 0 ? WO_W1_0 : j == 1 ? WO_W1_1 : j == 2 ? WO_W1_2 : WO_W1_3); J.K = D; J.N = 2 * FF; J.mode = 1; }
        else if (j < 8) { const int i = j - 4, l = i >> 1, post = i & 1;
            J.W = in[post ? 20 : 5] + (size_t)l * FF * D; J.gain = nullptr; J.Wt = WB + WO_W2 + (size_t)i * W2_SZ; J.K = FF; J.N = D; J.mode = 0; }
        else if (j == 8) { J.W = in[9]; J.gain = in[6]; J.Wt = WB + WO_AIN; J.K = D; J.N = PROJW; J.mode = 0; }
        else if (j == 9) { J.W = in[11]; J.gain = nullptr; J.Wt = WB + WO_AOUT; J.K = D; J.N = D; J.mode = 0; }
        else if (j == 10) { J.W = in[13]; J.gain = in[12]; J.Wt = WB + WO_KV; J.K = D; J.N = 1536; J.mode = 2; }
        else if (j == 11) { J.W = in[14]; J.gain = in[6] + D; J.Wt = WB + WO_Q; J.K = D; J.N = D; J.mode = 2; }
        else if (j == 12) { J.W = in[17]; J.gain = nullptr; J.Wt = WB + WO_BOUT; J.K = D; J.N = D; J.mode = 0; }
        else { const int l = j - 13; J.W = in[8] + (size_t)l * D * 512; J.gain = in[7] + l * D; J.Wt = WB + WO_MKV + (size_t)l * 512 * D; J.K = D; J.N = 512; J.mode = 0; }
        transpose_item(J, scr, r, lane);
    }
}
__device__ __forceinline__ void tail_convert(ArgsP ap, LAS unsigned char* lds, int M, int N, int G, int bx, int tid, int chunk, int tskip) {
    int rem = ((M / 256) * (N / 256)) % G;
    if (chunk <= 0 || rem == 0) return;
    rem += tskip; if (bx < rem || rem >= G) return;
    const int lane = tid & 63, wave = tid >> 6;
    convert_chunk(ap, (LAS float*)(lds + wave * 16384), (bx - rem) * NWAVES + wave, (G - rem) * NWAVES, lane, chunk);
    __syncthreads();
}
__device__ __forceinline__ void prep_phase(ArgsP ap, LAS unsigned char* lds, int vcu, int G, int tid) {
    const int lane = tid & 63, wave = tid >> 6;
    LAS float* scr = (LAS float*)(lds + wave * 16384);
    const int gw = vcu * NWAVES + wave, NGW = G * NWAVES;
    unsigned char* ws = ap->ws;
    typedef const float* cfp_t; const __attribute__((address_space(4))) cfp_t* in = (const __attribute__((address_space(4))) cfp_t*)ap->in;
    convert_chunk(ap, scr, gw, NGW, lane, 0);
    { const float* x = in[0]; bf16* hb = (bf16*)(ws + WS_HB); float* ssq = (float*)(ws + WS_SSQ);
      for (int m = gw; m < T; m += NGW) row_to_bf16(x + (size_t)m * D, hb + (size_t)m * D, ssq + (size_t)m * 4, lane);
      const float* mem = in[1]; bf16* mb = (bf16*)(ws + WS_MEMB); float* sm = (float*)(ws + WS_SSQM);
      for (int m = gw; m < BATCH * NMEM; m += NGW) row_to_bf16(mem + (size_t)m * D, mb + (size_t)m * D, sm + (size_t)m * 4, lane); }
    { const int* pos = (const int*)ap->in[2]; float* cs = (float*)(ws + WS_CS);
      for (int idx = vcu * NTHR + tid; idx < T * 8; idx += G * NTHR) { const int t = idx >> 3, i = idx & 7;
          const float invf = i == 0 ? 1.0f : i == 1 ? 0x1.8d275ep-3f : i == 2 ? 0x1.341190p-5f : i == 3 ? 0x1.ddee9cp-8f : i == 4 ? 0x1.72ba44p-10f : i == 5 ? 0x1.1f91f0p-12f : i == 6 ? 0x1.be2188p-15f : 0x1.5a0f4ep-17f;
          const float ang = (float)pos[t] * invf;
          double rev = (double)ang * 0.15915494309189533577; rev -= __builtin_floor(rev); const float f = (float)rev;
          cs[(size_t)t * 16 + i] = __builtin_amdgcn_cosf(f); cs[(size_t)t * 16 + 8 + i] = __builtin_amdgcn_sinf(f); } }
}

constexpr int MA_KS = 72, MA_VS = 264;
__device__ __forceinline__ void mem_attn_unit(LAS unsigned char* lds, const bf16* Q, int pq, const bf16* KV, bf16* Y, int py, int b, int h, int tb, int tid) {
    LAS bf16* Ks = (LAS bf16*)lds; LAS bf16* Vt = (LAS bf16*)(lds + 256 * MA_KS * 2);
    __syncthreads();
#pragma unroll
    for (int i = 0; i < 4; ++i) { const int idx = tid + NTHR * i, row = idx >> 3, chn = idx & 7;
        const bf16* src = KV + (size_t)(b * NMEM + row) * 512 + h * 64 + chn * 8;
        const v4u kk = *(const v4u*)src; *(LAS v4u*)(Ks + row * MA_KS + chn * 8) = kk;
        const v4u vv = *(const v4u*)(src + 256);
#pragma unroll
        for (int j = 0; j < 4; ++j) { Vt[(chn * 8 + 2 * j) * MA_VS + row] = (bf16)(vv[j] & 0xffffu); Vt[(chn * 8 + 2 * j + 1) * MA_VS + row] = (bf16)(vv[j] >> 16); } }
    __syncthreads();
    const int lane = tid & 63, wid = tid >> 6, r32 = lane & 31, hi = lane >> 5;
    const size_t t0 = (size_t)b * SEQ + tb * 256 + wid * 32;
    const bf16* qp = Q + (t0 + r32) * pq + h * 64 + hi * 8;
    bf16x8 qr[4];
#pragma unroll
    for (int d0 = 0; d0 < 4; ++d0) qr[d0] = *(const bf16x8*)(qp + d0 * 16);
    f32x16 s[8];
#pragma unroll
    for (int kb = 0; kb < 8; ++kb) { s[kb] = f32x16{};
#pragma unroll
        for (int d0 = 0; d0 < 4; ++d0) { const bf16x8 a = *(const LAS bf16x8*)(Ks + (kb * 32 + r32) * MA_KS + d0 * 16 + hi * 8); s[kb] = __builtin_amdgcn_mfma_f32_32x32x16_bf16(a, qr[d0], s[kb], 0, 0, 0); } }
    float mx = s[0][0];
#pragma unroll
    for (int kb = 0; kb < 8; ++kb)
#pragma unroll
        for (int r = 0; r < 16; ++r) mx = fmaxf(mx, s[kb][r]);
    mx = fmaxf(mx, __shfl_xor(mx, 32));
    const float mc = mx * C2; float l = 0.f;
    f32x16 o[2]; o[0] = f32x16{}; o[1] = f32x16{};
#pragma unroll
    for (int kb = 0; kb < 8; ++kb) {
#pragma unroll
        for (int r = 0; r < 16; ++r) { const float p = __builtin_amdgcn_exp2f(s[kb][r] * C2 - mc); s[kb][r] = p; l += p; }
#pragma unroll
        for (int s2 = 0; s2 < 2; ++s2) { v4u pw; pw.x = pk2(s[kb][8 * s2 + 0], s[kb][8 * s2 + 1]); pw.y = pk2(s[kb][8 * s2 + 2], s[kb][8 * s2 + 3]); pw.z = pk2(s[kb][8 * s2 + 4], s[kb][8 * s2 + 5]); pw.w = pk2(s[kb][8 * s2 + 6], s[kb][8 * s2 + 7]);
            const bf16x8 pb = __builtin_bit_cast(bf16x8, pw);
#pragma unroll
            for (int db = 0; db < 2; ++db) { const LAS bf16* vp = Vt + (db * 32 + r32) * MA_VS + kb * 32 + 16 * s2 + 4 * hi;
                const s16x4 lo = *(const LAS s16x4*)vp, hh = *(const LAS s16x4*)(vp + 8);
                const bf16x8 a = (bf16x8){lo[0], lo[1], lo[2], lo[3], hh[0], hh[1], hh[2], hh[3]};
                o[db] = __builtin_amdgcn_mfma_f32_32x32x16_bf16(a, pb, o[db], 0, 0, 0); } }
        __builtin_amdgcn_sched_barrier(0);
    }
    l += __shfl_xor(l, 32);
    const float inv = 1.0f / l;
    bf16* yp = Y + (t0 + r32) * py + h * 64 + 4 * hi;
#pragma unroll
    for (int db = 0; db < 2; ++db)
#pragma unroll
        for (int g = 0; g < 4; ++g) { v2u w; w.x = pk2(o[db][4 * g] * inv, o[db][4 * g + 1] * inv); w.y = pk2(o[db][4 * g + 2] * inv, o[db][4 * g + 3] * inv); *(v2u*)(yp + db * 32 + 8 * g) = w; }
}
__device__ __forceinline__ void mem_attn_phase(LAS unsigned char* lds, const bf16* Q, int pq, const bf16* KV, bf16* Y, int py, int vcu, int G, int tid) {
    for (int u = vcu; u < BATCH * 4 * (SEQ / 256); u += G) { const int tb = u & 31, h = (u >> 5) & 3, b = u >> 7; mem_attn_unit(lds, Q, pq, KV, Y, py, b, h, tb, tid); }
    __syncthreads();
}

__device__ __forceinline__ void unpack8(const v4u w, float* f) { f[0] = bf_lo(w.x); f[1] = bf_hi(w.x); f[2] = bf_lo(w.y); f[3] = bf_hi(w.y); f[4] = bf_lo(w.z); f[5] = bf_hi(w.z); f[6] = bf_lo(w.w); f[7] = bf_hi(w.w); }
__device__ __forceinline__ void conv_phase(const bf16* proj, bf16* y, const float* cw, int vcu, int G, int tid) {
    constexpr int RUN = 16, NCG = MIX / 8;
    for (int it = vcu * NTHR + tid; it < (T / RUN) * NCG; it += G * NTHR) {
        const int r = it / NCG, cg = it % NCG, t0 = r * RUN, ch = cg * 8;
        float w0[8], w1[8], w2[8], c1[8], c2[8];
#pragma unroll
        for (int i = 0; i < 8; ++i) { w0[i] = cw[ch + i]; w1[i] = cw[MIX + ch + i]; w2[i] = cw[2 * MIX + ch + i]; c1[i] = 0.f; c2[i] = 0.f; }
        if ((t0 & (SEQ - 1)) != 0) { float a[8], bq[8];
            const bf16* p2 = proj + (size_t)(t0 - 2) * PROJW + ch;
            unpack8(*(const v4u*)(p2 + MIX), a); unpack8(*(const v4u*)(p2 + 2 * MIX), bq);
#pragma unroll
            for (int i = 0; i < 8; ++i) c2[i] = a[i] * bq[i];
            unpack8(*(const v4u*)(p2 + PROJW + MIX), a); unpack8(*(const v4u*)(p2 + PROJW + 2 * MIX), bq);
#pragma unroll
            for (int i = 0; i < 8; ++i) c1[i] = a[i] * bq[i]; }
#pragma unroll 4
        for (int tt = 0; tt < RUN; ++tt) { const bf16* p = proj + (size_t)(t0 + tt) * PROJW + ch; float bg[8], cc[8], xx[8], o[8];
            unpack8(__builtin_nontemporal_load((const v4u*)p), bg); unpack8(__builtin_nontemporal_load((const v4u*)(p + MIX)), cc); unpack8(__builtin_nontemporal_load((const v4u*)(p + 2 * MIX)), xx);
#pragma unroll
            for (int i = 0; i < 8; ++i) { const float cx = cc[i] * xx[i]; o[i] = bg[i] * (w0[i] * c2[i] + w1[i] * c1[i] + w2[i] * cx); c2[i] = c1[i]; c1[i] = cx; }
            v4u w; w.x = pk2(o[0], o[1]); w.y = pk2(o[2], o[3]); w.z = pk2(o[4], o[5]); w.w = pk2(o[6], o[7]);
            st16_wt(y + (size_t)(t0 + tt) * D + ch, w); }
    }
}

__device__ __forceinline__ void combine_phase(const bf16* Ob, bf16* y, const float* lamp, const float* subln, int vcu, int G, int tid) {
    const int lane = tid & 63;
    const float d01 = wave_sum(lamp[lane] * lamp[64 + lane]), d23 = wave_sum(lamp[128 + lane] * lamp[192 + lane]);
    const float lam = expf(d01) - expf(d23) + LAM_INIT;
    const int sub = tid & 15, e = sub * 8;
    float gsub[8];
#pragma unroll
    for (int i = 0; i < 8; ++i) gsub[i] = subln[e + i] * (1.0f - LAM_INIT);
    for (int it = (vcu * NTHR + tid) >> 4; it < T * 6; it += (G * NTHR) >> 4) { const int t = it / 6, h = it % 6;
        const size_t off = (size_t)t * MIX + h * 128 + e; float a[8], bq[8], o[8]; float ss = 0.f;
        unpack8(__builtin_nontemporal_load((const v4u*)(Ob + off)), a); unpack8(__builtin_nontemporal_load((const v4u*)(Ob + (size_t)T * MIX + off)), bq);
#pragma unroll
        for (int i = 0; i < 8; ++i) { o[i] = a[i] - lam * bq[i]; ss += o[i] * o[i]; }
        ss += __shfl_xor(ss, 1); ss += __shfl_xor(ss, 2); ss += __shfl_xor(ss, 4); ss += __shfl_xor(ss, 8);
        const float rs = 1.0f / sqrtf(ss * (1.0f / 128.0f) + EPS);
        v4u w; w.x = pk2(o[0] * rs * gsub[0], o[1] * rs * gsub[1]); w.y = pk2(o[2] * rs * gsub[2], o[3] * rs * gsub[3]); w.z = pk2(o[4] * rs * gsub[4], o[5] * rs * gsub[5]); w.w = pk2(o[6] * rs * gsub[6], o[7] * rs * gsub[7]);
        st16_wt(y + (size_t)t * D + h * 128 + e, w); }
}
__device__ __forceinline__ void final_phase(float* out, const float* g, const bf16* hb, int vcu, int G, int tid) {
    const int lane = tid & 63, gw = vcu * NWAVES + (tid >> 6), NGW = G * NWAVES;
    f32x4 gv[4];
#pragma unroll
    for (int j = 0; j < 4; ++j) gv[j] = ((const f32x4*)g)[2 * lane + (j & 1) + 128 * (j >> 1)];
    for (int m = gw; m < T; m += NGW) { const v4u* hr = (const v4u*)(hb + (size_t)m * D) + lane; f32x4 v[4]; float s = 0.f;
#pragma unroll
        for (int j = 0; j < 2; ++j) { const v4u w = hr[64 * j]; v[2 * j] = (f32x4){bf_lo(w.x), bf_hi(w.x), bf_lo(w.y), bf_hi(w.y)}; v[2 * j + 1] = (f32x4){bf_lo(w.z), bf_hi(w.z), bf_lo(w.w), bf_hi(w.w)}; }
#pragma unroll
        for (int j = 0; j < 4; ++j) s += (v[j][0] * v[j][0] + v[j][1] * v[j][1]) + (v[j][2] * v[j][2] + v[j][3] * v[j][3]);
        const float rs = __builtin_amdgcn_rsqf(wave_sum(s) * (1.0f / D) + EPS);
        f32x4* orow = (f32x4*)(out + (size_t)m * D);
#pragma unroll
        for (int j = 0; j < 4; ++j) orow[2 * lane + (j & 1) + 128 * (j >> 1)] = v[j] * rs * gv[j]; }
}

#define RLX_AGENT __ATOMIC_RELAXED, __HIP_MEMORY_SCOPE_AGENT
#define XB_TMO      128
#define XB_XCNT(j)  (256  + 64 * (j))
#define XB_XSUB(j)  (1280 + 64 * (j))
#define XB_XGEN(j)  (2304 + 64 * (j))
#define XB_TOP      3328
#define XB_TOPGEN   3392
#define XCD_BAR_WORDS 3456
#define XB_SPIN_CAP (1u << 18)

__device__ __forceinline__ unsigned xb_ld(unsigned* p)              { return __hip_atomic_load(p, __ATOMIC_RELAXED, __HIP_MEMORY_SCOPE_AGENT); }
__device__ __forceinline__ unsigned xb_add(unsigned* p, unsigned v) { return __hip_atomic_fetch_add(p, v, __ATOMIC_RELAXED, __HIP_MEMORY_SCOPE_AGENT); }
__device__ __forceinline__ unsigned xb_xcc_id() { return (unsigned)__builtin_amdgcn_s_getreg((3 << 11) | 20) & 0xFu; }
#define XB_SPIN(cond, bar) do { unsigned _sp = 0; while (cond) { __builtin_amdgcn_s_sleep(1); \
    if ((++_sp & 255u) == 0u) { if (xb_ld(&(bar)[XB_TMO])) break; if (_sp > XB_SPIN_CAP) { atomicAdd(&(bar)[XB_TMO], 1u); break; } } } } while (0)

struct XcdBarrier {
    unsigned* bar; unsigned x;
    volatile LAS unsigned* st;
};

__device__ __forceinline__ XcdBarrier xcd_barrier_post(unsigned* bar, volatile LAS unsigned* st) {
    XcdBarrier b; b.bar = bar; b.x = xb_xcc_id(); b.st = st;
    if (threadIdx.x == 0) (void)xb_add(&bar[XB_XCNT(b.x)], 1u);
    return b;
}
__device__ __forceinline__ void xcd_barrier_complete(unsigned* bar, unsigned x, unsigned& nloc, unsigned& nx) {
    const unsigned G = gridDim.x * gridDim.y * gridDim.z;
    unsigned sum, cnt, mine, sp = 0u;
    for (;;) {
        sum = 0u; cnt = 0u; mine = 0u;
#pragma unroll
        for (unsigned j = 0; j < 16; ++j) { const unsigned c = xb_ld(&bar[XB_XCNT(j)]); sum += c; cnt += (c > 0u) ? 1u : 0u; mine = (j == x) ? c : mine; }
        if (sum == G) break;
        __builtin_amdgcn_s_sleep(1);
        if ((++sp & 255u) == 0u) { if (xb_ld(&bar[XB_TMO])) break; if (sp > XB_SPIN_CAP) { atomicAdd(&bar[XB_TMO], 1u); break; } }
    }
    nloc = mine > 0u ? mine : 1u; nx = cnt > 0u ? cnt : 1u;
}

__device__ __forceinline__ void xcd_barrier(const XcdBarrier& b) {
    asm volatile("s_waitcnt vmcnt(0)" ::: "memory");
    __syncthreads();
    if (threadIdx.x == 0) {
        unsigned* bar = b.bar;
        __builtin_amdgcn_s_waitcnt(0);
        unsigned nloc = b.st[0], nx = b.st[1];
        if (nloc == 0u) { xcd_barrier_complete(bar, b.x, nloc, nx); b.st[0] = nloc; b.st[1] = nx; }
        const unsigned old = xb_add(&bar[XB_XSUB(b.x)], 1u);
        const unsigned gen = old / nloc;
        if (old + 1u == (gen + 1u) * nloc) {
            asm volatile("buffer_wbl2 sc1\n\tbuffer_inv sc1\n\ts_waitcnt vmcnt(0)" ::: "memory");
            const unsigned og = xb_add(&bar[XB_TOP], 1u);
            const unsigned tg = og / nx;
            if (og + 1u == (tg + 1u) * nx) xb_add(&bar[XB_TOPGEN], 1u);
            else XB_SPIN(xb_ld(&bar[XB_TOPGEN]) == tg, bar);
            xb_add(&bar[XB_XGEN(b.x)], 1u);
            asm volatile("s_waitcnt vmcnt(0)" ::: "memory");
        } else {
            asm volatile("buffer_inv sc1" ::: "memory");
            XB_SPIN(xb_ld(&bar[XB_XGEN(b.x)]) == gen, bar);
            asm volatile("s_waitcnt vmcnt(0)" ::: "memory");
        }
    }
    __syncthreads();
}

__global__ void __launch_bounds__(NTHR, 2) mk_fwd(Args args) {
    extern __shared__ __attribute__((aligned(16))) unsigned char lds_raw[];
    LAS unsigned char* lds = (LAS unsigned char*)lds_raw;
    const int G = gridDim.x, bx = blockIdx.x;
    const int vcu = (G % 8 == 0) ? (bx % 8) * (G / 8) + bx / 8 : bx;
    volatile LAS unsigned* bst = (volatile LAS unsigned*)(lds + LDS_BYTES - 64);
    if (threadIdx.x < 2) bst[threadIdx.x] = 0u;
    __syncthreads();
    const XcdBarrier bar = xcd_barrier_post((unsigned*)args.ws, bst);
    const int s_lo = args.lo, s_hi = args.hi;
    for (int si = s_lo; si < s_hi; ++si) {
        ArgsP ap = (ArgsP)__builtin_amdgcn_kernarg_segment_ptr(); asm volatile("" : "+s"(ap));
        const __attribute__((address_space(4))) Step& st = ap->steps[si];
        int tid = threadIdx.x; asm volatile("" : "+v"(tid));
        const int kind = st.kind;
#ifndef MK_KMASK
#define MK_KMASK 0x1ff
#endif
#define KON(k) ((MK_KMASK >> (k)) & 1)
        if (KON(K_PREP) && kind == K_PREP) prep_phase(ap, lds, vcu, G, tid);
        else if (KON(K_SWIGLU) && kind == K_SWIGLU) { pg8::Gemm g{(const pg8::bf16_t*)st.A, (const pg8::bf16_t*)st.Bt, st.M, st.N, st.K}; pg8::StaticOrder S; S.init(st.M, st.N, G, bx);
            pg8::EpiSwiGLU E{(pg8::bf16_t*)st.p0, st.ldc, (const float*)st.p1, st.pad, (pg8::bf16_t*)st.p2, 1536, (const float*)st.p3}; pg8::gemm_phase<pg8::EpiSwiGLU, pg8::StaticOrder, true, true>(lds, g, S, E); tail_convert(ap, lds, st.M, st.N, G, bx, tid, (int)st.scale, st.tskip); }
        else if (KON(K_RES) && kind == K_RES) { pg8::Gemm g{(const pg8::bf16_t*)st.A, (const pg8::bf16_t*)st.Bt, st.M, st.N, st.K}; pg8::StaticOrder S; S.init(st.M, st.N, G, bx);
            pg8::EpiRes E{(pg8::bf16_t*)st.p2, (float*)st.p3, st.scale, (PG8_LAS float*)(lds + 131072)}; pg8::gemm_phase<pg8::EpiRes, pg8::StaticOrder, true, true>(lds, g, S, E); }
        else if (KON(K_SCALE) && kind == K_SCALE) { pg8::Gemm g{(const pg8::bf16_t*)st.A, (const pg8::bf16_t*)st.Bt, st.M, st.N, st.K}; pg8::StaticOrder S; S.init(st.M, st.N, G, (bx - st.coff + G) % G);
            pg8::EpiScale E{(pg8::bf16_t*)st.p0, st.ldc, (const float*)st.p1}; pg8::gemm_phase<pg8::EpiScale, pg8::StaticOrder, true, true>(lds, g, S, E); tail_convert(ap, lds, st.M, st.N, G, bx, tid, (int)st.scale, st.tskip); }
        else if (KON(K_ROPE) && kind == K_ROPE) { pg8::Gemm g{(const pg8::bf16_t*)st.A, (const pg8::bf16_t*)st.Bt, st.M, st.N, st.K}; pg8::StaticOrder S; S.init(st.M, st.N, G, bx);
            pg8::EpiRope E{(pg8::bf16_t*)st.p0, st.ldc, (const float*)st.p1, (const float*)st.p2, st.scale}; pg8::gemm_phase<pg8::EpiRope, pg8::StaticOrder, true, true>(lds, g, S, E); }
        else if (KON(K_MIXA) && kind == K_MIXA) { conv_phase((const bf16*)st.A, (bf16*)st.p0, (const float*)st.p1, vcu, G, tid);
            mem_attn_phase(lds, (const bf16*)st.A + 3 * MIX, PROJW, (const bf16*)st.p2, (bf16*)st.p0 + MIX, D, vcu, G, tid); }
        else if (KON(K_ATTN) && kind == K_ATTN) { attn_body::attn_phase<8>((char*)lds_raw, (const attn_body::bf16*)st.A, (const attn_body::bf16*)st.Bt, (const attn_body::bf16*)st.Bt + MIX, (attn_body::bf16*)st.p0, vcu, G); }
        else if (KON(K_COMB) && kind == K_COMB) { combine_phase((const bf16*)st.A, (bf16*)st.p0, (const float*)st.p1, (const float*)st.p2, vcu, G, tid);
            mem_attn_phase(lds, (const bf16*)st.p0 + MIX, D, (const bf16*)st.p3, (bf16*)st.p0 + MIX, D, vcu, G, tid); }
        else if (KON(K_FINAL) && kind == K_FINAL) final_phase((float*)st.p0, (const float*)st.p1, (const bf16*)st.p2, vcu, G, tid);
        if (st.sync_after && si + 1 < s_hi) xcd_barrier(bar);
    }
}

#ifndef MK_ONE_LAUNCH
#define MK_ONE_LAUNCH 1
#endif
extern "C" void kernel_launch(void* const* d_in, const int* in_sizes, int n_in, void* d_out, int out_size, void* d_ws, size_t ws_size, hipStream_t stream) {
    static int grid = 0;
    if (grid == 0) {
        if (n_in != 22 || in_sizes[0] != T * D || out_size != T * D || ws_size < WS_END) { fprintf(stderr, "kernel_launch: unexpected problem (n_in %d, in0 %d, out %d, ws %zu)\n", n_in, n_in > 0 ? in_sizes[0] : -1, out_size, ws_size); grid = -1; return; }
        int dev = 0, cus = 0, per_cu = 0;
        if (hipGetDevice(&dev) != hipSuccess || hipDeviceGetAttribute(&cus, hipDeviceAttributeMultiprocessorCount, dev) != hipSuccess) { grid = -1; return; }
        if (hipFuncSetAttribute((const void*)mk_fwd, hipFuncAttributeMaxDynamicSharedMemorySize, LDS_BYTES) != hipSuccess) { fprintf(stderr, "kernel_launch: hipFuncSetAttribute failed\n"); grid = -1; return; }
        if (hipOccupancyMaxActiveBlocksPerMultiprocessor(&per_cu, (const void*)mk_fwd, NTHR, LDS_BYTES) != hipSuccess || per_cu < 1) { fprintf(stderr, "kernel_launch: occupancy query says %d\n", per_cu); per_cu = 1; }
        (void)hipGetLastError();
        grid = cus;
    }
    if (grid < 0) return;
    unsigned char* ws = (unsigned char*)d_ws; bf16* WB = (bf16*)(ws + WS_W);
    bf16* hb = (bf16*)(ws + WS_HB); bf16* act = (bf16*)(ws + WS_ACT); bf16* kvb = (bf16*)(ws + WS_KV); bf16* y0 = (bf16*)(ws + WS_KV); bf16* qb = (bf16*)(ws + WS_ACT); bf16* ob = (bf16*)(ws + WS_OB);
    float* ssq = (float*)(ws + WS_SSQ); float* cs = (float*)(ws + WS_CS); bf16* memb = (bf16*)(ws + WS_MEMB); bf16* memkv = (bf16*)(ws + WS_MEMKV); float* ssqm = (float*)(ws + WS_SSQM);
    float* out = (float*)d_out;
    Args a{}; int n = 0;
    auto add = [&](int kind, int sync, int M, int N, int K, int ldc, float scale, const void* A, const void* Bt, void* p0, void* p1, void* p2, void* p3) {
        Step& s = a.steps[n++]; s.kind = kind; s.sync_after = sync; s.M = M; s.N = N; s.K = K; s.ldc = ldc; s.scale = scale; s.pad = 0; s.coff = 0; s.tskip = 0; s.A = A; s.Bt = Bt; s.p0 = p0; s.p1 = p1; s.p2 = p2; s.p3 = p3; };
    add(K_PREP, 1, 0, 0, 0, 0, 0.f, nullptr, nullptr, nullptr, nullptr, nullptr, nullptr);
    add(K_SCALE, 0, 512, 512, D, 512, 0.f, memb, WB + WO_MKV, memkv, ssqm, nullptr, nullptr); a.steps[n - 1].coff = 128;
    add(K_SCALE, 0, 512, 512, D, 512, 0.f, memb, WB + WO_MKV + (size_t)512 * D, memkv + 512 * 512, ssqm, nullptr, nullptr); a.steps[n - 1].coff = 132;
    add(K_SWIGLU, 1, T, 2 * FF, D, FF, 1.f, hb, WB + WO_W1_0, act, ssq, nullptr, nullptr); a.steps[n - 1].tskip = 8;
    add(K_RES, 1, T, D, FF, D, 0.5f, act, WB + WO_W2, nullptr, nullptr, hb, ssq);
    add(K_SCALE, 1, T, PROJW, D, PROJW, 2.f, hb, WB + WO_AIN, act, ssq, nullptr, nullptr);
    add(K_MIXA, 1, 0, 0, 0, 0, 0.f, act, nullptr, y0, (void*)d_in[10], memkv, nullptr);
    add(K_RES, 1, T, D, D, D, 1.0f, y0, WB + WO_AOUT, nullptr, nullptr, hb, ssq);
    add(K_SWIGLU, 1, T, 2 * FF, D, FF, 3.f, hb, WB + WO_W1_1, act, ssq, nullptr, nullptr);
    add(K_RES, 1, T, D, FF, D, 0.5f, act, WB + WO_W2 + W2_SZ, nullptr, nullptr, hb, ssq);
    add(K_SWIGLU, 1, T, 1536 + 2 * FF, D, FF, 0.f, hb, WB + WO_KV, act, ssq, kvb, cs); a.steps[n - 1].pad = 6;
    add(K_RES, 1, T, D, FF, D, 0.5f, act, WB + WO_W2 + 2 * W2_SZ, nullptr, nullptr, hb, ssq);
    add(K_ROPE, 1, T, D, D, D, C2, hb, WB + WO_Q, qb, ssq, cs, nullptr);
    add(K_ATTN, 1, 0, 0, 0, 0, 0.f, qb, kvb, ob, nullptr, nullptr, nullptr);
    add(K_COMB, 1, 0, 0, 0, 0, 0.f, ob, nullptr, qb, (void*)d_in[15], (void*)d_in[16], memkv + 512 * 512);
    add(K_RES, 1, T, D, D, D, 1.0f, qb, WB + WO_BOUT, nullptr, nullptr, hb, ssq);
    add(K_SWIGLU, 1, T, 2 * FF, D, FF, 0.f, hb, WB + WO_W1_3, act, ssq, nullptr, nullptr);
    add(K_RES, 1, T, D, FF, D, 0.5f, act, WB + WO_W2 + 3 * W2_SZ, nullptr, nullptr, hb, ssq);
    add(K_FINAL, 0, 0, 0, 0, 0, 0.f, nullptr, nullptr, out, (void*)d_in[21], hb, nullptr);
#ifndef MK_REPMASK
#define MK_REPMASK 0
#endif
#ifndef MK_EXTRASYNC
#define MK_EXTRASYNC 0
#endif
    if (MK_REPMASK || MK_EXTRASYNC) {
        Step tmp[MAX_STEPS]; int m = 0;
        for (int i = 0; i < n; ++i) { tmp[m++] = a.steps[i];
            if ((MK_REPMASK >> i) & 1) { if (!a.steps[i].sync_after) { tmp[m - 1].sync_after = 1; } Step d = a.steps[i]; d.sync_after = 1; if (d.kind == K_RES) { d.scale = 0.f; } tmp[m++] = d; }
            if (i == 5) for (int q = 0; q < MK_EXTRASYNC; ++q) { Step d{}; d.kind = 99; d.sync_after = 1; tmp[m++] = d; } }
        n = m; for (int i = 0; i < n; ++i) a.steps[i] = tmp[i];
    }
    for (int i = 0; i < 22; ++i) a.in[i] = d_in[i];
    a.out = out; a.ws = ws;
    if (hipMemsetAsync(ws + WS_CTL, 0, 16384, stream) != hipSuccess) { fprintf(stderr, "kernel_launch: memset failed\n"); return; }
#if MK_ONE_LAUNCH
    a.lo = 0; a.hi = n;
    void* kargs[] = {&a};
    hipError_t e = hipLaunchCooperativeKernel((const void*)mk_fwd, dim3(grid), dim3(NTHR), kargs, LDS_BYTES, stream);
    if (e != hipSuccess) fprintf(stderr, "kernel_launch: cooperative launch failed: %s\n", hipGetErrorString(e));
#else
    for (int lo = 0; lo < n;) { int hi = lo; while (hi < n && !a.steps[hi].sync_after) ++hi; if (hi < n) ++hi;
        a.lo = lo; a.hi = hi; hipLaunchKernelGGL(mk_fwd, dim3(grid), dim3(NTHR), LDS_BYTES, stream, a); lo = hi; }
#endif
}
```

Measured before the change: 1.545 ms.

## Fuse conv gate product into projection epilogue, prefetch next attention KV, add group barriers

The input-projection GEMM epilogue now multiplies the gate and x columns of the conv path and writes one narrower buffer, so the conv phase reads two streams instead of three. The attention loop issues the next unit's first K/V tile loads before the current unit finishes, and the output staging area moves so it does not overlap the prefetch slots. Rope cos/sin computation is folded into the input row-conversion loop. Several phase seams switch from a full-grid barrier to per-XCD group barriers, with atomic stores added so data is visible across groups. This trades extra synchronisation-correctness risk and more complex indexing for less memory traffic and fewer idle gaps between phases.

After: 1.528 ms (median of 3 runs). No clear change (-1.1%).

```diff
diff --git a/kernel.hip b/kernel.hip
--- a/kernel.hip
+++ b/kernel.hip
@@ -104,16 +104,26 @@
                 if (fq == 0) red[(rl0 + ai * HALF + m * 16) * 4 + wc] = ss; }
         asm volatile("s_waitcnt lgkmcnt(0)" ::: "memory"); __builtin_amdgcn_s_barrier(); asm volatile("" ::: "memory");
         const int tid = (wr * 4 + wc) * 64 + fq * 16 + fr;
-        if (tid < BM) { const f32x4 v = *(const PG8_LAS f32x4*)(red + tid * 4); ssq[(size_t)(u.pm * BM + tid) * 4 + u.pn] = (v[0] + v[1]) + (v[2] + v[3]); }
+        if (tid < BM) { const f32x4 v = *(const PG8_LAS f32x4*)(red + tid * 4); __hip_atomic_store(ssq + (size_t)(u.pm * BM + tid) * 4 + u.pn, (v[0] + v[1]) + (v[2] + v[3]), __ATOMIC_RELAXED, __HIP_MEMORY_SCOPE_AGENT); }
         asm volatile("s_waitcnt lgkmcnt(0)" ::: "memory"); __builtin_amdgcn_s_barrier(); asm volatile("" ::: "memory");
     }
 };
 struct EpiScale {
     static constexpr bool PERM = true, AFTER_DRAIN = false;
-    bf16_t* O; int ldc; const float* ssq;
+    bf16_t* O; int ldc; const float* ssq; int mlo, mhi;
     __device__ __forceinline__ void prefetch(float (&pre)[8], const Unit& u, int wr, int fr, int fq) const { prefetch_stats(pre, ssq, u, wr, fr, fq); }
     __device__ __forceinline__ void operator()(const f32x4 (&acc)[2][2][4][2], const Unit& u, int wr, int wc, int fr, int fq, const float (&pre)[8]) const {
-        const int row0 = u.pm * BM + wr * 64 + fr, col0 = u.pn * BM + wc * 32 + 8 * fq;
+        const int row0 = u.pm * BM + wr * 64 + fr;
+        if (u.pn >= mlo && u.pn < mhi) {
+            const int col0 = mlo * BM + (u.pn - mlo) * HALF + wc * 32 + 8 * fq;
+#pragma unroll
+            for (int ai = 0; ai < 2; ++ai)
+#pragma unroll
+                for (int m = 0; m < 4; ++m) { const int row = row0 + ai * HALF + m * 16; const float rs = row_rstd(pre[ai * 4 + m]), rs2 = rs * rs;
+                    store16_wt(O + (size_t)row * ldc + col0, pack8(acc[ai][0][m][0] * acc[ai][1][m][0] * rs2, acc[ai][0][m][1] * acc[ai][1][m][1] * rs2)); }
+            return;
+        }
+        const int col0 = (u.pn < mhi ? u.pn * BM : u.pn * BM - (mhi - mlo) * HALF) + wc * 32 + 8 * fq;
 #pragma unroll
         for (int ai = 0; ai < 2; ++ai)
 #pragma unroll
@@ -498,9 +508,9 @@
   #undef ROT
   return bad;
 }
-template<bool LATE> __device__ __forceinline__ bool attn_unit_fast(int qb,const bf16*Qb,const bf16*__restrict__ Kb,const bf16*__restrict__ Vb,bf16*Ob,char*shm){
+template<bool LATE> __device__ __forceinline__ bool attn_unit_fast(int qb,const bf16*Qb,const bf16*__restrict__ Kb,const bf16*__restrict__ Vb,bf16*Ob,char*shm,bool pre,const bf16*Kn,const bf16*Vn){
   int tid_=threadIdx.x; asm volatile("":"+v"(tid_)); const int tid=tid_,lane=tid&63,r32=lane&31,hi=lane>>5; const int wid=__builtin_amdgcn_readfirstlane(tid>>6);
-  constexpr int FK=0, FV=4*SLOTB, FWS=FV+4*2*SLOTB, FOST=0;
+  constexpr int FK=0, FV=4*SLOTB, FWS=FV+4*2*SLOTB;
   const int q0=qb*QB;
   const bf16*Qw=Qb+(long)(q0+wid*QBLK)*PQ;
   const unsigned lds0=(unsigned)(uintptr_t)shm;
@@ -516,7 +526,7 @@
   bf16x8 kf[8];
   const lds_cptr shm3=(lds_cptr)shm; const lds_cptr kp0=shm3+FK+hi*1024+r32*16; const lds_cptr vp0=shm3+FV+((lane>>4)&1)*32+(lane&3)*8+(4*hi+((lane&15)>>2))*64;
   const int NT=(q0+QB)/KVBLK;
-  DMA_K(0);DMA_V(0);DMA_K(1);
+  if(!pre){DMA_K(0);DMA_V(0);DMA_K(1);}
   bf16x8 qr[4];
   #pragma unroll
   for(int d0=0;d0<4;++d0)qr[d0]=*reinterpret_cast<const bf16x8*>(&Qw[(long)r32*PQ+d0*16+hi*8]);
@@ -524,7 +534,7 @@
   const int qrel=wid*QBLK+r32;
   #define CMASK(P0,P1,t) do{int jb_=(t)-(NT-4); if(jb_>=0)cmask(P0,P1,jb_,qrel,hi);}while(0)
   f32x16 pA0,pA1,pB0,pB1;
-  DMA_K(2);
+  if(!pre)DMA_K(2);
   WAIT_BAR(4);
   qkt(pA0,pA1,shm+FK,qr,r32,hi);asm volatile("s_nop 15\n\ts_nop 7":"+v"(pA0),"+v"(pA1));CMASK(pA0,pA1,0);
   _Pragma("unroll") for(int r=0;r<16;++r){pA0[r]=__builtin_amdgcn_exp2f(pA0[r]);pA1[r]=__builtin_amdgcn_exp2f(pA1[r]);}
@@ -630,13 +640,15 @@
   #undef DMAI
   #undef ENDW
   asm volatile("s_waitcnt lgkmcnt(0)\n\ts_barrier":::"memory");
+  if(Kn){ const bf16*kn=Kn+(long)lane*PK+wid*8; const bf16*vn=Vn+(long)(16*(wid&3)+(lane>>2))*PV+(wid>>2)*32+(lane&3)*8;
+    glds16(kn,RFL(kdst+KSL(0))); glds16(vn,RFL(vdst+2*KSL(0))); glds16(vn+64,RFL(vdst+2*KSL(0)+8192)); glds16(kn+(long)KVBLK*PK,RFL(kdst+KSL(1))); glds16(kn+(long)2*KVBLK*PK,RFL(kdst+KSL(2))); }
   {auto rr=__builtin_amdgcn_permlane32_swap(__float_as_uint(l_reg),__float_as_uint(l_reg),false,false);l_reg=__uint_as_float(rr[0])+__uint_as_float(rr[1]);}
   if(hi==0)wsf[32+r32]=l_reg;asm volatile("s_waitcnt lgkmcnt(0)":::"memory");
   float rli[16];
   #pragma unroll
   for(int r=0;r<16;++r)rli[r]=__builtin_amdgcn_rcpf(wsf[32+crow(r,hi)]);
   bf16*Ow=Ob+(long)(q0+wid*QBLK)*PO;
-  { bf16*stg=(bf16*)(shm+FOST)+wid*4096;
+  { bf16*stg=(bf16*)(shm+(wid<5?FWS+2048+wid*8192:wid<7?FV+2*SLOTB+(wid-5)*8192:FV+4*SLOTB));
     #pragma unroll
     for(int r=0;r<16;++r){const int orow=crow(r,hi);
       #pragma unroll
@@ -659,7 +671,7 @@
 }
 constexpr int ATTN_LDS_BYTES=LDS_BYTES;
 template<int THRL=8> __device__ __forceinline__ void attn_phase(char*lds,const bf16*Q,const bf16*K,const bf16*V,bf16*O,int vcu,int G){
-  const int nun=(G==256)?3:(24*32+G-1)/G;
+  const int nun=(G==256)?3:(24*32+G-1)/G; bool pre=false;
   for(int i=0;i<nun;++i){
     int vh,qb;
     if(G==256){ const int x=vcu>>5,j=vcu&31; vh=3*x+i; qb=(i==0)?j:(i==1)?((j<16)?j+16:j-16):((j<16)?31-2*j:62-2*j); }
@@ -668,9 +680,13 @@
     const long rb=(long)b*SEQ;
     const bool late=__builtin_amdgcn_readfirstlane((int)(threadIdx.x>>8))!=0;
     const bf16*Qp=Q+rb*PQ+h*128+c*64,*Kp=K+rb*PK+h*128+c*64,*Vp=V+rb*PV+h*128; bf16*Op=O+((long)c*BATCH*SEQ+rb)*PO+h*128;
-    bool bad; if(late) bad=attn_unit_fast<true>(qb,Qp,Kp,Vp,Op,lds); else bad=attn_unit_fast<false>(qb,Qp,Kp,Vp,Op,lds);
-    if(bad)
-      attn_unit<THRL,false>(qb,Q+rb*PQ+h*128+c*64,K+rb*PK+h*128+c*64,V+rb*PV+h*128,O+((long)c*BATCH*SEQ+rb)*PO+h*128,lds);
+    const bf16*Kn=nullptr,*Vn=nullptr;
+    if(i+1<nun){ int vh2=-1; if(G==256) vh2=3*(vcu>>5)+i+1; else { const int u2=vcu+(i+1)*G; if(u2<24*32) vh2=u2>>5; }
+      if(vh2>=0){ const int b2=vh2/12,r2=vh2%12,h2=r2>>1,c2=r2&1; Kn=K+(long)b2*SEQ*PK+h2*128+c2*64; Vn=V+(long)b2*SEQ*PV+h2*128; } }
+    bool bad; if(late) bad=attn_unit_fast<true>(qb,Qp,Kp,Vp,Op,lds,pre,Kn,Vn); else bad=attn_unit_fast<false>(qb,Qp,Kp,Vp,Op,lds,pre,Kn,Vn);
+    pre=(Kn!=nullptr)&&!bad;
+    if(bad){ asm volatile("s_waitcnt vmcnt(0)\n\ts_barrier":::"memory");
+      attn_unit<THRL,false>(qb,Q+rb*PQ+h*128+c*64,K+rb*PK+h*128+c*64,V+rb*PV+h*128,O+((long)c*BATCH*SEQ+rb)*PO+h*128,lds); }
   }
 }
 #undef SBAR
@@ -692,6 +708,7 @@
 constexpr int NWAVES = 8, NTHR = 512;
 constexpr int BATCH = 2, SEQ = 8192, T = BATCH * SEQ, D = 1024, FF = 2816, MIX = 768, NMEM = 256;
 constexpr int PROJW = 3 * MIX + 256;
+constexpr int PROJS = 2 * MIX + 256;
 constexpr float EPS = 1e-6f;
 constexpr float LAM_INIT = 0.35550906759096934f;
 constexpr float C2 = 0.125f * 1.4426950408889634f;
@@ -725,6 +742,7 @@
     int n0s = n0d; bool perm = false;
     if (J.mode == 1) { const int pn = n0d >> 8, j = n0d & 255; n0s = (j < 128) ? (128 * pn + j) : (FF + 128 * pn + (j - 128)); }
     if (J.mode == 2) perm = (n0d < MIX) && ((n0d & 63) == 0);
+    if (J.mode == 3 && n0d >= MIX && n0d < 3 * MIX) { const int pn = (n0d - MIX) >> 8, j = (n0d - MIX) & 255; n0s = (j < 128) ? (MIX + 128 * pn + j) : (2 * MIX + 128 * pn + (j - 128)); }
     const int c = lane & 7;
     f32x4 g0 = (f32x4){1.f, 1.f, 1.f, 1.f}, g1 = g0;
     if (J.gain) { g0 = *(const f32x4*)(J.gain + k0 + 8 * c); g1 = *(const f32x4*)(J.gain + k0 + 8 * c + 4); }
@@ -750,7 +768,7 @@
 #pragma unroll
     for (int h = 0; h < 2; ++h) { v4u w; w.x = pk2(v[2 * h][0], v[2 * h][1]); w.y = pk2(v[2 * h][2], v[2 * h][3]); w.z = pk2(v[2 * h + 1][0], v[2 * h + 1][1]); w.w = pk2(v[2 * h + 1][2], v[2 * h + 1][3]);
         st16_wt(orow + 8 * lane + 512 * h, w); }
-    if (lane < 4) ssqrow[lane] = (lane == 0) ? s : 0.f;
+    if (lane < 4) __hip_atomic_store(ssqrow + lane, (lane == 0) ? s : 0.f, __ATOMIC_RELAXED, __HIP_MEMORY_SCOPE_AGENT);
 }
 typedef const __attribute__((address_space(4))) Args* ArgsP;
 constexpr int I_W1 = (D / 64) * (2 * FF / 32), I_W2 = (FF / 64) * (D / 32), I_AIN = (D / 64) * (PROJW / 32), I_SQ = (D / 64) * (D / 32), I_KV = (D / 64) * (1536 / 32), I_MKV = (D / 64) * (512 / 32);
@@ -769,7 +787,7 @@
             J.W = in[post ? 19 : 4] + (size_t)l * D * 2 * FF; J.gain = in[post ? 18 : 3] + l * D; J.Wt = WB + (j == 0 ? WO_W1_0 : j == 1 ? WO_W1_1 : j == 2 ? WO_W1_2 : WO_W1_3); J.K = D; J.N = 2 * FF; J.mode = 1; }
         else if (j < 8) { const int i = j - 4, l = i >> 1, post = i & 1;
             J.W = in[post ? 20 : 5] + (size_t)l * FF * D; J.gain = nullptr; J.Wt = WB + WO_W2 + (size_t)i * W2_SZ; J.K = FF; J.N = D; J.mode = 0; }
-        else if (j == 8) { J.W = in[9]; J.gain = in[6]; J.Wt = WB + WO_AIN; J.K = D; J.N = PROJW; J.mode = 0; }
+        else if (j == 8) { J.W = in[9]; J.gain = in[6]; J.Wt = WB + WO_AIN; J.K = D; J.N = PROJW; J.mode = 3; }
         else if (j == 9) { J.W = in[11]; J.gain = nullptr; J.Wt = WB + WO_AOUT; J.K = D; J.N = D; J.mode = 0; }
         else if (j == 10) { J.W = in[13]; J.gain = in[12]; J.Wt = WB + WO_KV; J.K = D; J.N = 1536; J.mode = 2; }
         else if (j == 11) { J.W = in[14]; J.gain = in[6] + D; J.Wt = WB + WO_Q; J.K = D; J.N = D; J.mode = 2; }
@@ -793,21 +811,26 @@
     unsigned char* ws = ap->ws;
     typedef const float* cfp_t; const __attribute__((address_space(4))) cfp_t* in = (const __attribute__((address_space(4))) cfp_t*)ap->in;
     convert_chunk(ap, scr, gw, NGW, lane, 0);
-    { const float* x = in[0]; bf16* hb = (bf16*)(ws + WS_HB); float* ssq = (float*)(ws + WS_SSQ);
-      for (int m = gw; m < T; m += NGW) row_to_bf16(x + (size_t)m * D, hb + (size_t)m * D, ssq + (size_t)m * 4, lane);
+    { const float* x = in[0]; bf16* hb = (bf16*)(ws + WS_HB); float* ssq = (float*)(ws + WS_SSQ); const int* pos = (const int*)ap->in[2]; float* cs = (float*)(ws + WS_CS);
+      const int i = lane & 7;
+      const float invf = i == 0 ? 1.0f : i == 1 ? 0x1.8d275ep-3f : i == 2 ? 0x1.341190p-5f : i == 3 ? 0x1.ddee9cp-8f : i == 4 ? 0x1.72ba44p-10f : i == 5 ? 0x1.1f91f0p-12f : i == 6 ? 0x1.be2188p-15f : 0x1.5a0f4ep-17f;
+      for (int m = gw; m < T; m += NGW) { const float ang = (float)pos[m] * invf;
+          row_to_bf16(x + (size_t)m * D, hb + (size_t)m * D, ssq + (size_t)m * 4, lane);
+          double rev = (double)ang * 0.15915494309189533577; rev -= __builtin_floor(rev); const float f = (float)rev;
+          if (lane < 8) { __hip_atomic_store(cs + (size_t)m * 16 + i, __builtin_amdgcn_cosf(f), __ATOMIC_RELAXED, __HIP_MEMORY_SCOPE_AGENT); __hip_atomic_store(cs + (size_t)m * 16 + 8 + i, __builtin_amdgcn_sinf(f), __ATOMIC_RELAXED, __HIP_MEMORY_SCOPE_AGENT); } }
       const float* mem = in[1]; bf16* mb = (bf16*)(ws + WS_MEMB); float* sm = (float*)(ws + WS_SSQM);
       for (int m = gw; m < BATCH * NMEM; m += NGW) row_to_bf16(mem + (size_t)m * D, mb + (size_t)m * D, sm + (size_t)m * 4, lane); }
-    { const int* pos = (const int*)ap->in[2]; float* cs = (float*)(ws + WS_CS);
-      for (int idx = vcu * NTHR + tid; idx < T * 8; idx += G * NTHR) { const int t = idx >> 3, i = idx & 7;
-          const float invf = i == 0 ? 1.0f : i == 1 ? 0x1.8d275ep-3f : i == 2 ? 0x1.341190p-5f : i == 3 ? 0x1.ddee9cp-8f : i == 4 ? 0x1.72ba44p-10f : i == 5 ? 0x1.1f91f0p-12f : i == 6 ? 0x1.be2188p-15f : 0x1.5a0f4ep-17f;
-          const float ang = (float)pos[t] * invf;
-          double rev = (double)ang * 0.15915494309189533577; rev -= __builtin_floor(rev); const float f = (float)rev;
-          cs[(size_t)t * 16 + i] = __builtin_amdgcn_cosf(f); cs[(size_t)t * 16 + 8 + i] = __builtin_amdgcn_sinf(f); } }
 }
 
 constexpr int MA_KS = 72, MA_VS = 264;
 __device__ __forceinline__ void mem_attn_unit(LAS unsigned char* lds, const bf16* Q, int pq, const bf16* KV, bf16* Y, int py, int b, int h, int tb, int tid) {
     LAS bf16* Ks = (LAS bf16*)lds; LAS bf16* Vt = (LAS bf16*)(lds + 256 * MA_KS * 2);
+    const int lane = tid & 63, wid = tid >> 6, r32 = lane & 31, hi = lane >> 5;
+    const size_t t0 = (size_t)b * SEQ + tb * 256 + wid * 32;
+    const bf16* qp = Q + (t0 + r32) * pq + h * 64 + hi * 8;
+    bf16x8 qr[4];
+#pragma unroll
+    for (int d0 = 0; d0 < 4; ++d0) qr[d0] = *(const bf16x8*)(qp + d0 * 16);
     __syncthreads();
 #pragma unroll
     for (int i = 0; i < 4; ++i) { const int idx = tid + NTHR * i, row = idx >> 3, chn = idx & 7;
@@ -817,12 +840,6 @@
 #pragma unroll
         for (int j = 0; j < 4; ++j) { Vt[(chn * 8 + 2 * j) * MA_VS + row] = (bf16)(vv[j] & 0xffffu); Vt[(chn * 8 + 2 * j + 1) * MA_VS + row] = (bf16)(vv[j] >> 16); } }
     __syncthreads();
-    const int lane = tid & 63, wid = tid >> 6, r32 = lane & 31, hi = lane >> 5;
-    const size_t t0 = (size_t)b * SEQ + tb * 256 + wid * 32;
-    const bf16* qp = Q + (t0 + r32) * pq + h * 64 + hi * 8;
-    bf16x8 qr[4];
-#pragma unroll
-    for (int d0 = 0; d0 < 4; ++d0) qr[d0] = *(const bf16x8*)(qp + d0 * 16);
     f32x16 s[8];
 #pragma unroll
     for (int kb = 0; kb < 8; ++kb) { s[kb] = f32x16{};
@@ -856,7 +873,7 @@
 #pragma unroll
     for (int db = 0; db < 2; ++db)
 #pragma unroll
-        for (int g = 0; g < 4; ++g) { v2u w; w.x = pk2(o[db][4 * g] * inv, o[db][4 * g + 1] * inv); w.y = pk2(o[db][4 * g + 2] * inv, o[db][4 * g + 3] * inv); *(v2u*)(yp + db * 32 + 8 * g) = w; }
+        for (int g = 0; g < 4; ++g) { v2u w; w.x = pk2(o[db][4 * g] * inv, o[db][4 * g + 1] * inv); w.y = pk2(o[db][4 * g + 2] * inv, o[db][4 * g + 3] * inv); __hip_atomic_store((unsigned long long*)(yp + db * 32 + 8 * g), ((unsigned long long)w.y << 32) | w.x, __ATOMIC_RELAXED, __HIP_MEMORY_SCOPE_AGENT); }
 }
 __device__ __forceinline__ void mem_attn_phase(LAS unsigned char* lds, const bf16* Q, int pq, const bf16* KV, bf16* Y, int py, int vcu, int G, int tid) {
     for (int u = vcu; u < BATCH * 4 * (SEQ / 256); u += G) { const int tb = u & 31, h = (u >> 5) & 3, b = u >> 7; mem_attn_unit(lds, Q, pq, KV, Y, py, b, h, tb, tid); }
@@ -871,19 +888,14 @@
         float w0[8], w1[8], w2[8], c1[8], c2[8];
 #pragma unroll
         for (int i = 0; i < 8; ++i) { w0[i] = cw[ch + i]; w1[i] = cw[MIX + ch + i]; w2[i] = cw[2 * MIX + ch + i]; c1[i] = 0.f; c2[i] = 0.f; }
-        if ((t0 & (SEQ - 1)) != 0) { float a[8], bq[8];
-            const bf16* p2 = proj + (size_t)(t0 - 2) * PROJW + ch;
-            unpack8(*(const v4u*)(p2 + MIX), a); unpack8(*(const v4u*)(p2 + 2 * MIX), bq);
-#pragma unroll
-            for (int i = 0; i < 8; ++i) c2[i] = a[i] * bq[i];
-            unpack8(*(const v4u*)(p2 + PROJW + MIX), a); unpack8(*(const v4u*)(p2 + PROJW + 2 * MIX), bq);
-#pragma unroll
-            for (int i = 0; i < 8; ++i) c1[i] = a[i] * bq[i]; }
-#pragma unroll 4
-        for (int tt = 0; tt < RUN; ++tt) { const bf16* p = proj + (size_t)(t0 + tt) * PROJW + ch; float bg[8], cc[8], xx[8], o[8];
-            unpack8(__builtin_nontemporal_load((const v4u*)p), bg); unpack8(__builtin_nontemporal_load((const v4u*)(p + MIX)), cc); unpack8(__builtin_nontemporal_load((const v4u*)(p + 2 * MIX)), xx);
-#pragma unroll
-            for (int i = 0; i < 8; ++i) { const float cx = cc[i] * xx[i]; o[i] = bg[i] * (w0[i] * c2[i] + w1[i] * c1[i] + w2[i] * cx); c2[i] = c1[i]; c1[i] = cx; }
+        if ((t0 & (SEQ - 1)) != 0) {
+            const bf16* p2 = proj + (size_t)(t0 - 2) * PROJS + MIX + ch;
+            unpack8(*(const v4u*)p2, c2); unpack8(*(const v4u*)(p2 + PROJS), c1); }
+#pragma unroll 8
+        for (int tt = 0; tt < RUN; ++tt) { const bf16* p = proj + (size_t)(t0 + tt) * PROJS + ch; float bg[8], cx[8], o[8];
+            unpack8(__builtin_nontemporal_load((const v4u*)p), bg); unpack8(__builtin_nontemporal_load((const v4u*)(p + MIX)), cx);
+#pragma unroll
+            for (int i = 0; i < 8; ++i) { o[i] = bg[i] * (w0[i] * c2[i] + w1[i] * c1[i] + w2[i] * cx[i]); c2[i] = c1[i]; c1[i] = cx[i]; }
             v4u w; w.x = pk2(o[0], o[1]); w.y = pk2(o[2], o[3]); w.z = pk2(o[4], o[5]); w.w = pk2(o[6], o[7]);
             st16_wt(y + (size_t)(t0 + tt) * D + ch, w); }
     }
@@ -961,6 +973,24 @@
         if ((++sp & 255u) == 0u) { if (xb_ld(&bar[XB_TMO])) break; if (sp > XB_SPIN_CAP) { atomicAdd(&bar[XB_TMO], 1u); break; } }
     }
     nloc = mine > 0u ? mine : 1u; nx = cnt > 0u ? cnt : 1u;
+}
+
+#define GB_SUB(g) (4096 + 64 * (g))
+#define GB_GEN(g) (4608 + 64 * (g))
+__device__ __forceinline__ void group_barrier(const XcdBarrier& b, unsigned g, unsigned nmem) {
+    asm volatile("s_waitcnt vmcnt(0)" ::: "memory");
+    __syncthreads();
+    if (threadIdx.x == 0) {
+        unsigned* bar = b.bar;
+        __builtin_amdgcn_s_waitcnt(0);
+        const unsigned old = xb_add(&bar[GB_SUB(g)], 1u);
+        const unsigned gen = old / nmem;
+        asm volatile("buffer_inv sc1" ::: "memory");
+        if (old + 1u == (gen + 1u) * nmem) xb_add(&bar[GB_GEN(g)], 1u);
+        else XB_SPIN(xb_ld(&bar[GB_GEN(g)]) == gen, bar);
+        asm volatile("s_waitcnt vmcnt(0)" ::: "memory");
+    }
+    __syncthreads();
 }
 
 __device__ __forceinline__ void xcd_barrier(const XcdBarrier& b) {
@@ -1015,16 +1045,16 @@
         else if (KON(K_RES) && kind == K_RES) { pg8::Gemm g{(const pg8::bf16_t*)st.A, (const pg8::bf16_t*)st.Bt, st.M, st.N, st.K}; pg8::StaticOrder S; S.init(st.M, st.N, G, bx);
             pg8::EpiRes E{(pg8::bf16_t*)st.p2, (float*)st.p3, st.scale, (PG8_LAS float*)(lds + 131072)}; pg8::gemm_phase<pg8::EpiRes, pg8::StaticOrder, true, true>(lds, g, S, E); }
         else if (KON(K_SCALE) && kind == K_SCALE) { pg8::Gemm g{(const pg8::bf16_t*)st.A, (const pg8::bf16_t*)st.Bt, st.M, st.N, st.K}; pg8::StaticOrder S; S.init(st.M, st.N, G, (bx - st.coff + G) % G);
-            pg8::EpiScale E{(pg8::bf16_t*)st.p0, st.ldc, (const float*)st.p1}; pg8::gemm_phase<pg8::EpiScale, pg8::StaticOrder, true, true>(lds, g, S, E); tail_convert(ap, lds, st.M, st.N, G, bx, tid, (int)st.scale, st.tskip); }
+            pg8::EpiScale E{(pg8::bf16_t*)st.p0, st.ldc, (const float*)st.p1, st.pad & 255, (st.pad & 255) + (st.pad >> 8)}; pg8::gemm_phase<pg8::EpiScale, pg8::StaticOrder, true, true>(lds, g, S, E); tail_convert(ap, lds, st.M, st.N, G, bx, tid, (int)st.scale, st.tskip); }
         else if (KON(K_ROPE) && kind == K_ROPE) { pg8::Gemm g{(const pg8::bf16_t*)st.A, (const pg8::bf16_t*)st.Bt, st.M, st.N, st.K}; pg8::StaticOrder S; S.init(st.M, st.N, G, bx);
             pg8::EpiRope E{(pg8::bf16_t*)st.p0, st.ldc, (const float*)st.p1, (const float*)st.p2, st.scale}; pg8::gemm_phase<pg8::EpiRope, pg8::StaticOrder, true, true>(lds, g, S, E); }
         else if (KON(K_MIXA) && kind == K_MIXA) { conv_phase((const bf16*)st.A, (bf16*)st.p0, (const float*)st.p1, vcu, G, tid);
-            mem_attn_phase(lds, (const bf16*)st.A + 3 * MIX, PROJW, (const bf16*)st.p2, (bf16*)st.p0 + MIX, D, vcu, G, tid); }
+            mem_attn_phase(lds, (const bf16*)st.A + 2 * MIX, PROJS, (const bf16*)st.p2, (bf16*)st.p0 + MIX, D, vcu, G, tid); }
         else if (KON(K_ATTN) && kind == K_ATTN) { attn_body::attn_phase<8>((char*)lds_raw, (const attn_body::bf16*)st.A, (const attn_body::bf16*)st.Bt, (const attn_body::bf16*)st.Bt + MIX, (attn_body::bf16*)st.p0, vcu, G); }
         else if (KON(K_COMB) && kind == K_COMB) { combine_phase((const bf16*)st.A, (bf16*)st.p0, (const float*)st.p1, (const float*)st.p2, vcu, G, tid);
             mem_attn_phase(lds, (const bf16*)st.p0 + MIX, D, (const bf16*)st.p3, (bf16*)st.p0 + MIX, D, vcu, G, tid); }
         else if (KON(K_FINAL) && kind == K_FINAL) final_phase((float*)st.p0, (const float*)st.p1, (const bf16*)st.p2, vcu, G, tid);
-        if (st.sync_after && si + 1 < s_hi) xcd_barrier(bar);
+        if (st.sync_after && si + 1 < s_hi) { if (st.sync_after == 2) group_barrier(bar, (unsigned)bx & 7u, (unsigned)G >> 3); else xcd_barrier(bar); }
     }
 }
 
@@ -1055,7 +1085,7 @@
     add(K_SCALE, 0, 512, 512, D, 512, 0.f, memb, WB + WO_MKV + (size_t)512 * D, memkv + 512 * 512, ssqm, nullptr, nullptr); a.steps[n - 1].coff = 132;
     add(K_SWIGLU, 1, T, 2 * FF, D, FF, 1.f, hb, WB + WO_W1_0, act, ssq, nullptr, nullptr); a.steps[n - 1].tskip = 8;
     add(K_RES, 1, T, D, FF, D, 0.5f, act, WB + WO_W2, nullptr, nullptr, hb, ssq);
-    add(K_SCALE, 1, T, PROJW, D, PROJW, 2.f, hb, WB + WO_AIN, act, ssq, nullptr, nullptr);
+    add(K_SCALE, 1, T, PROJW, D, PROJS, 2.f, hb, WB + WO_AIN, act, ssq, nullptr, nullptr); a.steps[n - 1].pad = 3 | (6 << 8);
     add(K_MIXA, 1, 0, 0, 0, 0, 0.f, act, nullptr, y0, (void*)d_in[10], memkv, nullptr);
     add(K_RES, 1, T, D, D, D, 1.0f, y0, WB + WO_AOUT, nullptr, nullptr, hb, ssq);
     add(K_SWIGLU, 1, T, 2 * FF, D, FF, 3.f, hb, WB + WO_W1_1, act, ssq, nullptr, nullptr);
@@ -1082,9 +1112,12 @@
             if (i == 5) for (int q = 0; q < MK_EXTRASYNC; ++q) { Step d{}; d.kind = 99; d.sync_after = 1; tmp[m++] = d; } }
         n = m; for (int i = 0; i < n; ++i) a.steps[i] = tmp[i];
     }
+#if MK_ONE_LAUNCH
+    if (!(MK_REPMASK || MK_EXTRASYNC) && grid % 8 == 0) { const int seams[5] = {3, 7, 8, 10, 16}; for (int q = 0; q < 5; ++q) a.steps[seams[q]].sync_after = 2; }
+#endif
     for (int i = 0; i < 22; ++i) a.in[i] = d_in[i];
     a.out = out; a.ws = ws;
-    if (hipMemsetAsync(ws + WS_CTL, 0, 16384, stream) != hipSuccess) { fprintf(stderr, "kernel_launch: memset failed\n"); return; }
+    if (hipMemsetAsync(ws + WS_CTL, 0, 24576, stream) != hipSuccess) { fprintf(stderr, "kernel_launch: memset failed\n"); return; }
 #if MK_ONE_LAUNCH
     a.lo = 0; a.hi = n;
     void* kargs[] = {&a};
```
